# Performance work log

Hardware: AMD Instinct MI355X
Metric: run time of the kernel (lower is better)

The kernel has to match this reference:

```python
"""Hybrid diffusion / flow-matching backbone layer over latent tokens with a context prefix.

Inputs:
  x      (BATCH, SEQ, D_MODEL)      noisy latent tokens, flattened GRID_W-wide grid
  c      (BATCH, D_MODEL)           per-sample conditioning vector (timestep + pooled condition)
  ctx    (BATCH, CTX_LEN, D_MODEL)  context tokens (un-noised prefix, no grid)
  c_ctx  (D_MODEL,)                 learned modulation vector for context tokens
  per-layer weights stacked on a leading DEPTH axis.
Output:
  (BATCH, SEQ, D_MODEL) latent stream after DEPTH layers.

Each layer: macaron half-step SwiGLU -> parallel token mixing (2-D grid Fourier mixing of
one channel-group set || bidirectional chunkwise mLSTM) merged by per-channel sigmoid
gates and one output projection -> second half-step SwiGLU. Every sub-layer uses sandwich
RMSNorm and adaLN shift/scale/gate from SiLU(c) (latent) or SiLU(c_ctx) (context).
"""
import jax, jax.numpy as jnp
from jax import lax

D_MODEL = 1024
BATCH = 4
SEQ = 4096
DEPTH = 1

GRID_W = 64
CTX_LEN = 256
FF_HALF = 2816
F_GROUPS = 4
F_GROUP_DIM = 128
F_WIDTH = F_GROUPS * F_GROUP_DIM
M_HEADS = 4
M_HEAD_DIM = 256
M_WIDTH = M_HEADS * M_HEAD_DIM
CONV_K = 3
CHUNK = 128
N_ADA = 9
EPS = 1e-6

COL_F = 0
COL_Q = COL_F + F_WIDTH
COL_K = COL_Q + M_WIDTH
COL_V = COL_K + M_WIDTH
COL_O = COL_V + M_WIDTH
COL_GATES = COL_O + M_WIDTH
COL_BR = COL_GATES + 4 * M_HEADS
IN_WIDTH = COL_BR + 2 * D_MODEL


def rmsnorm(x, g):
    xf = x.astype(jnp.float32)
    y = xf * lax.rsqrt(jnp.mean(xf * xf, axis=-1, keepdims=True) + EPS)
    return (y * g.astype(jnp.float32)).astype(x.dtype)


def modulate(x, shift, scale):
    return x * (1 + scale) + shift


def ada_params(cvec, w, b):
    m = jax.nn.silu(cvec) @ w + b
    return m.reshape(cvec.shape[0], N_ADA, 1, D_MODEL)


def swiglu(u, w13, w2):
    a, b = jnp.split(u @ w13, 2, axis=-1)
    return (jax.nn.silu(a) * b) @ w2


def half_ffn(h, shift, scale, gate, g_pre, g_post, w13, w2):
    u = modulate(rmsnorm(h, g_pre), shift, scale)
    return h + 0.5 * gate * rmsnorm(swiglu(u, w13, w2), g_post)


def dwconv(x, w, b):
    y = lax.conv_general_dilated(
        x, w[:, None, :].astype(x.dtype), window_strides=(1,),
        padding=[(CONV_K // 2, CONV_K // 2)],
        dimension_numbers=("NWC", "WIO", "NWC"),
        feature_group_count=x.shape[-1])
    return y + b


def to_heads(x):
    B, T, _ = x.shape
    return x.reshape(B, T, M_HEADS, M_HEAD_DIM).transpose(0, 2, 1, 3)


def fourier_latent(xf):
    B, T, _ = xf.shape
    rows = T // GRID_W
    z = xf.astype(jnp.float32).reshape(B, rows, GRID_W, F_GROUPS, F_GROUP_DIM)
    y = jnp.fft.fftn(z, axes=(1, 2, 4), norm="ortho").real
    return y.reshape(B, T, F_WIDTH).astype(xf.dtype)


def fourier_context(xf):
    B, T, _ = xf.shape
    z = xf.astype(jnp.float32).reshape(B, T, F_GROUPS, F_GROUP_DIM)
    y = jnp.fft.fftn(z, axes=(1, 3), norm="ortho").real
    return y.reshape(B, T, F_WIDTH).astype(xf.dtype)


def project(u, w_in, b_in, conv_w, conv_b):
    B, T, _ = u.shape
    p = u @ w_in + b_in
    xf = p[..., COL_F:COL_Q]
    qk = jax.nn.silu(dwconv(p[..., COL_Q:COL_V], conv_w, conv_b))
    q = to_heads(qk[..., :M_WIDTH])
    k = to_heads(qk[..., M_WIDTH:])
    v = to_heads(p[..., COL_V:COL_O])
    o = p[..., COL_O:COL_GATES]
    gates = p[..., COL_GATES:COL_BR].astype(jnp.float32)
    gates = gates.reshape(B, T, 4, M_HEADS).transpose(2, 0, 3, 1)
    gate_pre = (gates[0], jax.nn.log_sigmoid(gates[1]), gates[2], jax.nn.log_sigmoid(gates[3]))
    g_f = p[..., COL_BR:COL_BR + D_MODEL]
    g_m = p[..., COL_BR + D_MODEL:]
    return xf, q, k, v, o, gate_pre, g_f, g_m


def mlstm_scan(q, k, v, li, lf, state):
    """Stabilised chunkwise mLSTM in one direction.
    q,k,v (B,H,T,dh); li = log input gate, lf = log forget gate (B,H,T).
    state = (C (B,H,dk,dv), n (B,H,dk), m (B,H)); true C = C*exp(m)."""
    B, H, T, DK = q.shape
    NC = T // CHUNK

    def chunks(a):
        a = a.astype(jnp.float32).reshape(B, H, NC, CHUNK, *a.shape[3:])
        return jnp.moveaxis(a, 2, 0)

    qc, kc, vc, lic, lfc = map(chunks, (q, k * (DK ** -0.5), v, li, lf))
    lower = jnp.tril(jnp.ones((CHUNK, CHUNK), dtype=bool))

    def step(carry, inp):
        C, n, m = carry
        qx, kx, vx, lix, lfx = inp
        b = jnp.cumsum(lfx, axis=-1)
        dmat = b[..., :, None] - b[..., None, :] + lix[..., None, :]
        dmat = jnp.where(lower, dmat, -jnp.inf)
        inter = b + m[..., None]
        m_t = jnp.maximum(inter, jnp.max(dmat, axis=-1))
        w = jnp.exp(dmat - m_t[..., None])
        a = jnp.exp(inter - m_t)
        s = jnp.einsum("bhtd,bhsd->bhts", qx, kx) * w
        num = a[..., None] * jnp.einsum("bhtd,bhde->bhte", qx, C) + jnp.einsum("bhts,bhse->bhte", s, vx)
        den = a * jnp.einsum("bhtd,bhd->bht", qx, n) + jnp.sum(s, axis=-1)
        h = num / jnp.maximum(jnp.abs(den), jnp.exp(-m_t))[..., None]
        bL = b[..., -1]
        g = bL[..., None] - b + lix
        m_new = jnp.maximum(bL + m, jnp.max(g, axis=-1))
        decay = jnp.exp(bL + m - m_new)
        wk = jnp.exp(g - m_new[..., None])
        C_new = decay[..., None, None] * C + jnp.einsum("bhsd,bhse->bhde", kx * wk[..., None], vx)
        n_new = decay[..., None] * n + jnp.einsum("bhs,bhsd->bhd", wk, kx)
        return (C_new, n_new, m_new), h

    state_out, hs = lax.scan(step, state, (qc, kc, vc, lic, lfc))
    h = jnp.moveaxis(hs, 0, 2).reshape(B, H, T, -1)
    return h.astype(q.dtype), state_out


def bidir_mlstm(q, k, v, gate_pre, state_f, state_b):
    li_f, lf_f, li_b, lf_b = gate_pre
    h_f, s_f = mlstm_scan(q, k, v, li_f, lf_f, state_f)
    flip = lambda a: jnp.flip(a, axis=2)
    h_b, s_b = mlstm_scan(flip(q), flip(k), flip(v), flip(li_b), flip(lf_b), state_b)
    return h_f + flip(h_b), s_f, s_b


def merge(y_fourier, h, o, g_f, g_m, head_g, w_four, w_mproj, w_out):
    B, H, T, dh = h.shape
    hn = rmsnorm(h.transpose(0, 2, 1, 3), head_g.reshape(M_HEADS, M_HEAD_DIM)).reshape(B, T, M_WIDTH)
    hm = jax.nn.sigmoid(o) * hn
    y = jax.nn.sigmoid(g_f) * (y_fourier @ w_four) + jax.nn.sigmoid(g_m) * (hm @ w_mproj)
    return y @ w_out


def token_mixing(h_lat, h_ctx, mod_l, mod_c, g_pre, g_post, w_in, b_in, conv_w, conv_b,
                 head_g, w_four, w_mproj, w_out, update_ctx):
    sh_l, sc_l, gt_l = mod_l
    sh_c, sc_c, gt_c = mod_c
    pl = project(modulate(rmsnorm(h_lat, g_pre), sh_l, sc_l), w_in, b_in, conv_w, conv_b)
    pc = project(modulate(rmsnorm(h_ctx, g_pre), sh_c, sc_c), w_in, b_in, conv_w, conv_b)
    B = h_ctx.shape[0]
    zero = (jnp.zeros((B, M_HEADS, M_HEAD_DIM, M_HEAD_DIM), jnp.float32),
            jnp.zeros((B, M_HEADS, M_HEAD_DIM), jnp.float32),
            jnp.zeros((B, M_HEADS), jnp.float32))
    h_c, s_f, s_b = bidir_mlstm(pc[1], pc[2], pc[3], pc[5], zero, zero)
    h_l, _, _ = bidir_mlstm(pl[1], pl[2], pl[3], pl[5], s_f, s_b)
    out_l = merge(fourier_latent(pl[0]), h_l, pl[4], pl[6], pl[7], head_g, w_four, w_mproj, w_out)
    new_lat = h_lat + gt_l * rmsnorm(out_l, g_post)
    new_ctx = None
    if update_ctx:
        out_c = merge(fourier_context(pc[0]), h_c, pc[4], pc[6], pc[7], head_g, w_four, w_mproj, w_out)
        new_ctx = h_ctx + gt_c * rmsnorm(out_c, g_post)
    return new_lat, new_ctx


def setup_inputs(seed: int = 0) -> dict:
    key = jax.random.key(seed)
    ks = jax.random.split(key, 20)
    nrm = lambda k, shape, s: jax.random.normal(k, shape, jnp.float32) * s
    D = D_MODEL
    b_in = nrm(ks[10], (DEPTH, IN_WIDTH), 0.02)
    f_bias = jnp.linspace(3.0, 6.0, M_HEADS, dtype=jnp.float32)
    b_in = b_in.at[:, COL_GATES + M_HEADS:COL_GATES + 2 * M_HEADS].add(f_bias)
    b_in = b_in.at[:, COL_GATES + 3 * M_HEADS:COL_GATES + 4 * M_HEADS].add(f_bias)
    return {
        "x": nrm(ks[0], (BATCH, SEQ, D), 1.0),
        "c": nrm(ks[1], (BATCH, D), 1.0),
        "ctx": nrm(ks[2], (BATCH, CTX_LEN, D), 1.0),
        "c_ctx": nrm(ks[3], (D,), 1.0),
        "w_ada": nrm(ks[4], (DEPTH, D, N_ADA * D), D ** -0.5),
        "b_ada": nrm(ks[5], (DEPTH, N_ADA * D), 0.02),
        "norm_g": 1.0 + nrm(ks[6], (DEPTH, 6, D), 0.05),
        "w13_a": nrm(ks[7], (DEPTH, D, 2 * FF_HALF), D ** -0.5),
        "w2_a": nrm(ks[8], (DEPTH, FF_HALF, D), FF_HALF ** -0.5),
        "w_in": nrm(ks[9], (DEPTH, D, IN_WIDTH), D ** -0.5),
        "b_in": b_in,
        "conv_w": nrm(ks[11], (DEPTH, CONV_K, 2 * M_WIDTH), CONV_K ** -0.5),
        "conv_b": nrm(ks[12], (DEPTH, 2 * M_WIDTH), 0.02),
        "head_g": 1.0 + nrm(ks[13], (DEPTH, M_WIDTH), 0.05),
        "w_four": nrm(ks[14], (DEPTH, F_WIDTH, D), F_WIDTH ** -0.5),
        "w_mproj": nrm(ks[15], (DEPTH, M_WIDTH, D), M_WIDTH ** -0.5),
        "w_out": nrm(ks[16], (DEPTH, D, D), D ** -0.5),
        "w13_b": nrm(ks[17], (DEPTH, D, 2 * FF_HALF), D ** -0.5),
        "w2_b": nrm(ks[18], (DEPTH, FF_HALF, D), FF_HALF ** -0.5),
    }


def reference(x, c, ctx, c_ctx, w_ada, b_ada, norm_g, w13_a, w2_a, w_in, b_in, conv_w, conv_b,
              head_g, w_four, w_mproj, w_out, w13_b, w2_b):
    h_lat = x
    h_ctx = ctx
    for l in range(DEPTH):
        last = l == DEPTH - 1
        ml = ada_params(c, w_ada[l], b_ada[l])
        mc = ada_params(c_ctx[None], w_ada[l], b_ada[l])
        g = norm_g[l]
        h_lat = half_ffn(h_lat, ml[:, 0], ml[:, 1], ml[:, 2], g[0], g[1], w13_a[l], w2_a[l])
        h_ctx = half_ffn(h_ctx, mc[:, 0], mc[:, 1], mc[:, 2], g[0], g[1], w13_a[l], w2_a[l])
        h_lat, h_ctx_new = token_mixing(
            h_lat, h_ctx, (ml[:, 3], ml[:, 4], ml[:, 5]), (mc[:, 3], mc[:, 4], mc[:, 5]),
            g[2], g[3], w_in[l], b_in[l], conv_w[l], conv_b[l], head_g[l],
            w_four[l], w_mproj[l], w_out[l], not last)
        h_lat = half_ffn(h_lat, ml[:, 6], ml[:, 7], ml[:, 8], g[4], g[5], w13_b[l], w2_b[l])
        if not last:
            h_ctx = half_ffn(h_ctx_new, mc[:, 6], mc[:, 7], mc[:, 8], g[4], g[5], w13_b[l], w2_b[l])
    return h_lat
```

## Files before the change

kernel.hip:

```cpp
#include <hip/hip_runtime.h>
#include <hip/hip_cooperative_groups.h>
#include <cstdio>
#include <cstdint>
namespace cg = cooperative_groups;

#define LAS __attribute__((address_space(3)))
typedef unsigned short bf16;
typedef short bf16x8 __attribute__((ext_vector_type(8)));
typedef float f32x4 __attribute__((ext_vector_type(4)));
typedef float f32x2 __attribute__((ext_vector_type(2)));
typedef unsigned u32x4 __attribute__((ext_vector_type(4)));
typedef unsigned u32x2 __attribute__((ext_vector_type(2)));

constexpr int D = 1024, NB = 4, SEQ = 4096, CTXL = 256, FF = 2816, NH = 4, DH = 256, CH = 128;
constexpr int TLAT = NB * SEQ;
constexpr int TCTX = NB * CTXL;
constexpr int MTOK = TLAT + TCTX;
constexpr int INW = 6672;
constexpr int PLEN = CTXL + SEQ;
constexpr int NCHK = PLEN / CH;
constexpr float EPS = 1e-6f;
constexpr int NTHR = 512, NWAVE = 8;
constexpr int LDS_BYTES = 147456;

constexpr size_t MiB = 1u << 20;
constexpr size_t WS_MOD = 0;
constexpr size_t WS_BAR = 256 * 1024;
constexpr size_t WS_GATES = 512 * 1024;
constexpr size_t WS_TOKSC = 2 * MiB;
constexpr size_t WS_CHSC = 5 * MiB;
constexpr size_t WS_WG = 7 * MiB;
constexpr size_t WS_XCH = 6 * MiB;
constexpr size_t WS_XCNT = WS_BAR + 16 * 1024;
constexpr size_t WS_W13 = 8 * MiB, WS_W2 = 19 * MiB, WS_WIN = 25 * MiB, WS_WFOUR = 38 * MiB, WS_WMPROJ = 40 * MiB, WS_WOUT = 42 * MiB;
constexpr size_t WS_XFT = 8 * MiB;
constexpr size_t WS_U = 44 * MiB;
constexpr size_t WS_U2 = 210 * MiB;
constexpr size_t WS_ACT = 78 * MiB;
constexpr size_t WS_Y1 = 172 * MiB;
constexpr size_t WS_Y1C = 44 * MiB;
constexpr size_t WS_QPRE = 78 * MiB;
constexpr size_t WS_KPRE = 110 * MiB;
constexpr size_t WS_VT = 144 * MiB;
constexpr size_t WS_Q = 178 * MiB;
constexpr size_t WS_UF = 142 * MiB;
constexpr size_t WS_KT = 44 * MiB;
constexpr size_t WS_HF = 78 * MiB, WS_HB = 110 * MiB;
constexpr size_t WS_HM = 174 * MiB;
constexpr size_t DO_TF = 32 * MiB;
constexpr size_t WS_W13B = 44 * MiB, WS_W2B = 55 * MiB;
constexpr size_t WS_TM = 78 * MiB;
constexpr size_t WS_OUTL = 110 * MiB;
constexpr size_t WS_D12 = 110 * MiB;
constexpr size_t WS_ACT2 = 142 * MiB;
constexpr size_t WS_Y3 = 164 * MiB;
constexpr size_t WS_NEED = 256 * MiB;
constexpr size_t DO_D1 = 0, DO_P = 32 * MiB, DO_U3 = 32 * MiB;

constexpr int COL_F = 0, COL_Q = 512, COL_K = 1536, COL_V = 2560, COL_O = 3584, COL_GATES = 4608, COL_GF = 4624, COL_GM = 5648;
constexpr int ROW_Q = 0, ROW_K = 1024, ROW_V = 2048, ROW_F = 3072, ROW_O = 3584, ROW_GF = 4608, ROW_GM = 5632, WIN_ROWS = 6656;

struct Params {
    const float *x, *c, *ctx, *c_ctx, *w_ada, *b_ada, *norm_g, *w13_a, *w2_a, *w_in, *b_in, *conv_w, *conv_b, *head_g, *w_four, *w_mproj, *w_out, *w13_b, *w2_b;
    float* out; unsigned char* ws;
};

typedef __bf16 bf16x2_t __attribute__((ext_vector_type(2)));
__device__ __forceinline__ unsigned f2bf(float f) { return (unsigned)__builtin_bit_cast(unsigned short, (__bf16)f); }
__device__ __forceinline__ unsigned pk2(float lo, float hi) { bf16x2_t v; v[0] = (__bf16)lo; v[1] = (__bf16)hi; return __builtin_bit_cast(unsigned, v); }
__device__ __forceinline__ float bf2f(unsigned b) { return __builtin_bit_cast(float, b << 16); }
__device__ __forceinline__ float bflo(unsigned w) { return __builtin_bit_cast(float, w << 16); }
__device__ __forceinline__ float bfhi(unsigned w) { return __builtin_bit_cast(float, w & 0xffff0000u); }
__device__ __forceinline__ unsigned cvt_pk_bf16(float lo, float hi) { return pk2(lo, hi); }
#define DPP_F(v, ctrl) __builtin_bit_cast(float, __builtin_amdgcn_update_dpp(0, __builtin_bit_cast(int, (v)), (ctrl), 0xf, 0xf, false))
__device__ __forceinline__ float row16_sum(float v) {
    v += DPP_F(v, 0xB1);
    v += DPP_F(v, 0x4E);
    v += DPP_F(v, 0x141);
    v += DPP_F(v, 0x140);
    return v;
}
__device__ __forceinline__ float rlane(float v, int l) { return __builtin_bit_cast(float, __builtin_amdgcn_readlane(__builtin_bit_cast(int, v), l)); }
__device__ __forceinline__ float wave_sum(float v) { v = row16_sum(v); return (rlane(v, 0) + rlane(v, 16)) + (rlane(v, 32) + rlane(v, 48)); }
__device__ __forceinline__ float sigmoidf_(float x) { return __builtin_amdgcn_rcpf(1.0f + __expf(-x)); }
__device__ __forceinline__ float siluf_(float x) { return x * __builtin_amdgcn_rcpf(1.0f + __expf(-x)); }
#define LDS_WAIT() asm volatile("s_waitcnt lgkmcnt(0)" ::: "memory")
#define VM_WAIT() asm volatile("s_waitcnt vmcnt(0)" ::: "memory")

namespace pg8 {
constexpr int BM = 256, BK = 64, HALF = 128, HTB = HALF * BK * 2, STAGE_BYTES = 8 * HTB, NXCD = 8, WGM = 8;
__host__ __device__ __forceinline__ int lds_byte(int r, int c) { const int st = (r >> 4) * 2 + (c >> 5), rr = r & 15, cc = c & 31, ob = rr * 64 + cc * 2; return st * 1024 + (ob ^ (((ob >> 9) & 1) << 5)); }
__host__ __device__ __forceinline__ void stage_rc(int b, int& R, int& C) { const int st = b / 1024, sb = b % 1024, swz = sb ^ (((sb >> 9) & 1) << 5); R = (st >> 1) * 16 + swz / 64; C = (st & 1) * 32 + (swz % 64) / 2; }
__host__ __device__ __forceinline__ int perm32(int rho) { const int n = rho >> 4, i = rho & 15; return 8 * (i >> 2) + 4 * n + (i & 3); }

struct Unit { const char* A; const char* B; int kind, pm, pn, nt, kq; };
struct Seg { const char* A0; const char* B0; int nM, nN, kind, ksplit; };
struct Sched {
    Seg s[4]; int G, c; size_t tstep;
    int ntk;
    __device__ __forceinline__ bool pick(const Seg& sg, long& L, Unit& u) const {
        const int nwg = sg.nM * sg.nN * sg.ksplit;
        if (L >= nwg) { L -= nwg; return false; }
        if (sg.ksplit > 1) { const int tiles = sg.nM * sg.nN, kq = (int)L / tiles, tl = (int)L % tiles; u.pm = tl % sg.nM; u.pn = tl / sg.nM; u.kind = sg.kind;
            const int kt0 = kq * 6 - (kq > 6 ? 2 : 0); u.nt = kq < 6 ? 6 : 4; u.kq = kq;
            u.A = sg.A0 + (size_t)u.pm * tstep + kt0 * 128; u.B = sg.B0 + (size_t)u.pn * tstep + kt0 * 128; return true; }
        u.nt = ntk; u.kq = 0;
        int wgid = (int)L; { const int q = nwg / NXCD, r = nwg % NXCD, xcd = wgid % NXCD, off = wgid / NXCD; wgid = (xcd < r ? xcd * (q + 1) : r * (q + 1) + (xcd - r) * q) + off; }
        const int nig = WGM * sg.nN, gid = wgid / nig, fm = gid * WGM, gsz = (sg.nM - fm) < WGM ? (sg.nM - fm) : WGM;
        u.pm = fm + ((wgid % nig) % gsz); u.pn = (wgid % nig) / gsz; u.kind = sg.kind;
        u.A = sg.A0 + (size_t)u.pm * tstep; u.B = sg.B0 + (size_t)u.pn * tstep; return true;
    }
    __device__ __forceinline__ bool next(int i, Unit& u) const {
        long L = (long)i * G + c;
        if (pick(s[0], L, u)) return true;
        if (pick(s[1], L, u)) return true;
        if (pick(s[2], L, u)) return true;
        if (pick(s[3], L, u)) return true;
        return false;
    }
};

struct SchedY {
    Sched base; const char* Ag; const char* Bg;
    __device__ __forceinline__ bool next(int i, Unit& u) const {
        if (i > 3) return false;
        long L = base.c; Unit t;
        if (i == 0) { base.pick(base.s[1], L, t); u = t; return true; }
        base.pick(base.s[0], L, t);
        if (i == 1) { u = t; return true; }
        u.kind = 0; u.pm = t.pm; u.pn = 2 * t.pn + (i - 2); u.nt = base.ntk; u.kq = 0;
        u.A = Ag + (size_t)u.pm * base.tstep; u.B = Bg + (size_t)u.pn * base.tstep; return true;
    }
};
template <class Epi, class SchedT>
__device__ __forceinline__ void gemm_phase(LAS unsigned char* lds, const int K, const SchedT& S, const Epi& E) {
    int tid_ = threadIdx.x; asm volatile("" : "+v"(tid_));
    const int tid = tid_, wid = __builtin_amdgcn_readfirstlane(tid >> 6), lane = tid & 63, wr = wid >> 2, wc = wid & 3, fr = lane & 15, fq = lane >> 4;
    unsigned voffA[2], voffB[2];
#pragma unroll
    for (int i = 0; i < 2; ++i) { int R, C; stage_rc(tid * 16 + i * 8192, R, C); const int Rb = (R & ~31) + perm32(R & 31);
        voffA[i] = (unsigned)(R * K + C) * 2u; voffB[i] = (unsigned)(Rb * K + C) * 2u; }
    const size_t kstep = (size_t)(BK * 2);
    const size_t hstep = (size_t)HALF * K * 2;
    const unsigned ldsw = (unsigned)wid * 1024u;
    const int aoff = lds_byte(wr * 64 + fr, fq * 8), boff = lds_byte(wc * 32 + fr, fq * 8);
#define PG8_SA(b, h) (((b) * 2 + (h)) * HTB)
#define PG8_SB(b, h) ((4 + (b) * 2 + (h)) * HTB)
#define PG8_STAGE(bufoff, gbase, voff) do { _Pragma("unroll") for (int _i = 0; _i < 2; ++_i) \
        __builtin_amdgcn_global_load_lds((const unsigned*)((const char*)(gbase) + (voff)[_i]), (LAS unsigned*)(lds + (bufoff) + ldsw + _i * 8192), 16, 0, 0); } while (0)
#define PG8_LDA(dst, b, h) do { _Pragma("unroll") for (int m = 0; m < 4; ++m) _Pragma("unroll") for (int k = 0; k < 2; ++k) dst[m][k] = *(const LAS bf16x8*)(lds + PG8_SA(b, h) + aoff + m * 2048 + k * 1024); } while (0)
#define PG8_LDB(dst, b, h) do { _Pragma("unroll") for (int n = 0; n < 2; ++n) _Pragma("unroll") for (int k = 0; k < 2; ++k) dst[n][k] = *(const LAS bf16x8*)(lds + PG8_SB(b, h) + boff + n * 2048 + k * 1024); } while (0)
#define PG8_MMA(ai, bj, At, Bt) do { __builtin_amdgcn_s_setprio(1); _Pragma("unroll") for (int m = 0; m < 4; ++m) _Pragma("unroll") for (int n = 0; n < 2; ++n) _Pragma("unroll") for (int k = 0; k < 2; ++k) \
        acc[ai][bj][m][n] = __builtin_amdgcn_mfma_f32_16x16x32_bf16(Bt[n][k], At[m][k], acc[ai][bj][m][n], 0, 0, 0); __builtin_amdgcn_s_setprio(0); } while (0)
#define PG8_WAIT_V(n) asm volatile("s_waitcnt vmcnt(" #n ")" ::: "memory")
#define PG8_WAIT_L(n) asm volatile("s_waitcnt lgkmcnt(" #n ")" ::: "memory")
#define PG8_BAR __builtin_amdgcn_s_barrier()
#define PG8_SCHED __builtin_amdgcn_sched_barrier(0)
    Unit cur, nxt; int ui = 0;
    if (!S.next(0, cur)) return;
    f32x4 acc[2][2][4][2];
#pragma unroll
    for (int a = 0; a < 2; ++a)
#pragma unroll
        for (int b = 0; b < 2; ++b)
#pragma unroll
            for (int m = 0; m < 4; ++m)
#pragma unroll
                for (int n = 0; n < 2; ++n) acc[a][b][m][n] = (f32x4){0.f, 0.f, 0.f, 0.f};
    bf16x8 At[4][2], B0[2][2], B1[2][2];
    const char* cA = cur.A; const char* cB = cur.B;
    PG8_STAGE(PG8_SB(0, 0), cB, voffB); PG8_STAGE(PG8_SB(0, 1), cB + hstep, voffB); PG8_STAGE(PG8_SA(0, 0), cA, voffA); PG8_STAGE(PG8_SA(0, 1), cA + hstep, voffA);
    if (wr == 1) PG8_BAR;
    PG8_WAIT_V(2); PG8_BAR;
    PG8_STAGE(PG8_SB(1, 0), cB + kstep, voffB); PG8_STAGE(PG8_SA(1, 0), cA + kstep, voffA); PG8_STAGE(PG8_SB(1, 1), cB + hstep + kstep, voffB);
    PG8_WAIT_V(6); PG8_BAR;
    for (;;) {
        const bool has_next = S.next(ui + 1, nxt);
        const char* nA = has_next ? nxt.A : cA; const char* nB = has_next ? nxt.B : cB;
        const int nt = cur.nt;
        for (int t = 0; t < nt; t += 2) {
            const bool last = (t == nt - 2);
            const char* a1 = cA + (size_t)(t + 1) * kstep;
            const char* a2 = last ? nA : cA + (size_t)(t + 2) * kstep; const char* b2 = last ? nB : cB + (size_t)(t + 2) * kstep;
            const char* a3 = a2 + kstep; const char* b3 = b2 + kstep;
            PG8_LDB(B0, 0, 0); PG8_LDB(B1, 0, 1); PG8_SCHED; PG8_LDA(At, 0, 0); PG8_STAGE(PG8_SA(1, 1), a1 + hstep, voffA);
            PG8_WAIT_V(8); PG8_WAIT_L(0); PG8_BAR; PG8_MMA(0, 0, At, B0); PG8_MMA(0, 1, At, B1); PG8_BAR; PG8_SCHED;
            PG8_LDA(At, 0, 1); PG8_STAGE(PG8_SB(0, 0), b2, voffB); PG8_STAGE(PG8_SB(0, 1), b2 + hstep, voffB); PG8_STAGE(PG8_SA(0, 0), a2, voffA);
            PG8_WAIT_V(8); PG8_WAIT_L(0); PG8_BAR; PG8_MMA(1, 0, At, B0); PG8_MMA(1, 1, At, B1); PG8_BAR; PG8_SCHED;
            PG8_LDB(B0, 1, 0); PG8_LDB(B1, 1, 1); PG8_SCHED; PG8_LDA(At, 1, 0); PG8_STAGE(PG8_SA(0, 1), a2 + hstep, voffA);
            PG8_WAIT_V(8); PG8_WAIT_L(0); PG8_BAR; PG8_MMA(0, 0, At, B0); PG8_MMA(0, 1, At, B1); PG8_BAR; PG8_SCHED;
            PG8_LDA(At, 1, 1); PG8_STAGE(PG8_SB(1, 0), b3, voffB); PG8_STAGE(PG8_SB(1, 1), b3 + hstep, voffB); PG8_STAGE(PG8_SA(1, 0), a3, voffA);
            PG8_WAIT_V(8); PG8_WAIT_L(0); PG8_BAR; PG8_MMA(1, 0, At, B0); PG8_MMA(1, 1, At, B1); PG8_BAR; PG8_SCHED;
        }
        if (wr == 0) PG8_BAR;
        { int fr2 = fr, fq2 = fq; asm volatile("" : "+v"(fr2), "+v"(fq2));
          E(acc, cur, wr, wc, fr2, fq2); }
        if (!has_next) break;
#pragma unroll
        for (int a = 0; a < 2; ++a)
#pragma unroll
            for (int b = 0; b < 2; ++b)
#pragma unroll
                for (int m = 0; m < 4; ++m)
#pragma unroll
                    for (int n = 0; n < 2; ++n) acc[a][b][m][n] = (f32x4){0.f, 0.f, 0.f, 0.f};
        cur = nxt; cA = nA; cB = nB; ++ui;
        if (wr == 1) PG8_BAR;
    }
    PG8_WAIT_V(0);
    PG8_BAR;
#undef PG8_SA
#undef PG8_SB
#undef PG8_STAGE
#undef PG8_LDA
#undef PG8_LDB
#undef PG8_MMA
#undef PG8_WAIT_V
#undef PG8_WAIT_L
#undef PG8_BAR
#undef PG8_SCHED
}
}

#define ACC_T const f32x4 (&acc)[2][2][4][2]
template <class T> __device__ __forceinline__ T ldg(const void* base, unsigned boff) { return *(const T*)((const char*)base + boff); }
#ifndef WT_STORES
#define WT_STORES 0
#endif
template <class T> __device__ __forceinline__ void stg(void* base, unsigned boff, const T& v) {
    static_assert(sizeof(T) == 16, "16-byte stores only");
#if WT_STORES
    const __amdgpu_buffer_rsrc_t rs = __builtin_amdgcn_make_buffer_rsrc(base, (short)0, 0x7fffffff, 0x00020000);
    __builtin_amdgcn_raw_buffer_store_b128(__builtin_bit_cast(u32x4, v), rs, boff, 0, 16);
#else
    *(T*)((char*)base + boff) = v;
#endif
}
__device__ __forceinline__ u32x4 pack8(const f32x4& v0, const f32x4& v1) { u32x4 w; w.x = cvt_pk_bf16(v0[0], v0[1]); w.y = cvt_pk_bf16(v0[2], v0[3]); w.z = cvt_pk_bf16(v1[0], v1[1]); w.w = cvt_pk_bf16(v1[2], v1[3]); return w; }
#define ROWGROUPS(ai, m) _Pragma("unroll") for (int ai = 0; ai < 2; ++ai) _Pragma("unroll") for (int m = 0; m < 4; ++m)

struct EpiSwiglu {
    bf16* O;
    __device__ __forceinline__ void operator()(ACC_T, const pg8::Unit& u, int wr, int wc, int fr, int fq) const {
        const unsigned off0 = (unsigned)((u.pm * 256 + wr * 64 + fr) * FF + u.pn * 128 + wc * 32 + 8 * fq) * 2u;
        ROWGROUPS(ai, m) {
            const f32x4 a0 = acc[ai][0][m][0], a1 = acc[ai][0][m][1], b0 = acc[ai][1][m][0], b1 = acc[ai][1][m][1];
            f32x4 h0, h1;
#pragma unroll
            for (int j = 0; j < 4; ++j) { h0[j] = a0[j] * b0[j] * __builtin_amdgcn_rcpf(1.0f + __builtin_amdgcn_exp2f(-a0[j])); h1[j] = a1[j] * b1[j] * __builtin_amdgcn_rcpf(1.0f + __builtin_amdgcn_exp2f(-a1[j])); }
            stg(O, off0 + (unsigned)((ai * 128 + m * 16) * FF * 2), pack8(h0, h1));
        }
    }
};

struct EpiProjA {
    bf16 *Oq, *Ok, *Ovt, *Oxt; const float* b_in; float* G;
    __device__ __forceinline__ void operator()(ACC_T, const pg8::Unit& u, int wr, int wc, int fr, int fq) const {
        const int row0 = u.pm * 256 + wr * 64 + fr, col0 = u.pn * 256 + wc * 32 + 8 * fq;
        if (u.kind == 4) {
            if (wc == 0 && fq < 2) { const f32x4 b0 = ldg<f32x4>(b_in, (unsigned)(COL_GATES + 8 * fq) * 4u), b1 = ldg<f32x4>(b_in, (unsigned)(COL_GATES + 8 * fq + 4) * 4u);
                const unsigned g0 = (unsigned)(row0 * 16 + 8 * fq) * 4u;
                ROWGROUPS(ai, m) { stg(G, g0 + (unsigned)((ai * 128 + m * 16) * 64), acc[ai][0][m][0] + b0); stg(G, g0 + (unsigned)((ai * 128 + m * 16) * 64) + 16, acc[ai][0][m][1] + b1); } }
            return; }
        if (u.kind == 0) {
            const bool isk = u.pn >= 4; if (!isk && u.pm >= TLAT / 256) return;
            bf16* O = isk ? Ok : Oq; const int colq = col0 - (isk ? 1024 : 0); const unsigned boff = (unsigned)((isk ? COL_K : COL_Q) + colq) * 4u;
            const unsigned off0 = (unsigned)(row0 * D + colq) * 2u;
#pragma unroll
            for (int bj = 0; bj < 2; ++bj) {
                const f32x4 bv0 = ldg<f32x4>(b_in, boff + bj * 512), bv1 = ldg<f32x4>(b_in, boff + bj * 512 + 16);
                ROWGROUPS(ai, m) stg(O, off0 + (unsigned)((ai * 128 + m * 16) * D * 2) + bj * 256, pack8(acc[ai][bj][m][0] + bv0, acc[ai][bj][m][1] + bv1));
            }
        } else {
            bf16* O = u.kind == 2 ? Ovt : Oxt; const int ldc = u.kind == 2 ? MTOK : TLAT; const unsigned boff = (unsigned)((u.kind == 2 ? COL_V : COL_F) + row0) * 4u;
            const unsigned off0 = (unsigned)(row0 * ldc + col0) * 2u;
            ROWGROUPS(ai, m) { const float bb = ldg<float>(b_in, boff + (unsigned)((ai * 128 + m * 16) * 4)); const unsigned o = off0 + (unsigned)((ai * 128 + m * 16) * ldc * 2);
#pragma unroll
                for (int bj = 0; bj < 2; ++bj) stg(O, o + bj * 256, pack8(acc[ai][bj][m][0] + bb, acc[ai][bj][m][1] + bb)); }
        }
    }
};
__device__ __forceinline__ void store_bf16_tile(bf16* O, ACC_T, const pg8::Unit& u, int wr, int wc, int fr, int fq) {
    const unsigned off0 = (unsigned)((u.pm * 256 + wr * 64 + fr) * D + u.pn * 256 + wc * 32 + 8 * fq) * 2u;
    ROWGROUPS(ai, m) { const unsigned o = off0 + (unsigned)((ai * 128 + m * 16) * D * 2);
#pragma unroll
        for (int bj = 0; bj < 2; ++bj) stg(O, o + bj * 256, pack8(acc[ai][bj][m][0], acc[ai][bj][m][1])); }
}
struct EpiBf16 { bf16* O; __device__ __forceinline__ void operator()(ACC_T, const pg8::Unit& u, int wr, int wc, int fr, int fq) const { store_bf16_tile(O, acc, u, wr, wc, fr, fq); } };
struct EpiDownA { bf16* Y1; float* Y1C;
    __device__ __forceinline__ void operator()(ACC_T, const pg8::Unit& u, int wr, int wc, int fr, int fq) const {
        if (u.kind == 0) { store_bf16_tile(Y1, acc, u, wr, wc, fr, fq); return; }
        const unsigned off0 = (unsigned)(((u.kq * TCTX + u.pm * 256 + wr * 64 + fr) * D) + u.pn * 256 + wc * 32 + 8 * fq) * 4u;
        ROWGROUPS(ai, m) { const unsigned o = off0 + (unsigned)((ai * 128 + m * 16) * D * 4);
#pragma unroll
            for (int bj = 0; bj < 2; ++bj) { stg(Y1C, o + bj * 512, acc[ai][bj][m][0]); stg(Y1C, o + bj * 512 + 16, acc[ai][bj][m][1]); } }
    }
};
struct EpiX {
    bf16 *HM, *TF; const bf16 *HF, *HB; const float *b_in, *head_g; LAS float* red;
    __device__ __forceinline__ void operator()(ACC_T, const pg8::Unit& u, int wr, int wc, int fr, int fq) const {
        if (u.kind == 1) { store_bf16_tile(TF, acc, u, wr, wc, fr, fq); return; }
        const int col0 = u.pn * 256 + wc * 32 + 8 * fq, rt0 = wr * 64 + fr;
        const unsigned off0 = (unsigned)((u.pm * 256 + rt0) * D + col0) * 2u;
#pragma unroll
        for (int am = 0; am < 4; ++am) { const int ai = am >> 1, mb = (am & 1) * 2;
            u32x4 hp[4][2];
#pragma unroll
            for (int m = mb; m < mb + 2; ++m) { const unsigned o = off0 + (unsigned)((ai * 128 + m * 16) * D * 2); float s = 0.f;
#pragma unroll
                for (int bj = 0; bj < 2; ++bj) { const u32x4 a = ldg<u32x4>(HF, o + bj * 256), b = ldg<u32x4>(HB, o + bj * 256); u32x4 hq;
#pragma unroll
                    for (int q = 0; q < 4; ++q) { const float h0 = bflo(a[q]) + bflo(b[q]), h1 = bfhi(a[q]) + bfhi(b[q]); hq[q] = pk2(h0, h1); const float g0 = bflo(hq[q]), g1 = bfhi(hq[q]); s += g0 * g0 + g1 * g1; }
                    hp[m][bj] = hq; }
                s += __shfl_xor(s, 16); s += __shfl_xor(s, 32);
                if (fq == 0) red[(ai * 128 + m * 16 + rt0) * 4 + wc] = s; }
            LDS_WAIT(); __builtin_amdgcn_s_barrier(); asm volatile("" ::: "memory");
#pragma unroll
            for (int bj = 0; bj < 2; ++bj) {
                const unsigned cb = (unsigned)(col0 + bj * 128) * 4u;
                const f32x4 bo0 = ldg<f32x4>(b_in, COL_O * 4 + cb), bo1 = ldg<f32x4>(b_in, COL_O * 4 + cb + 16), hg0 = ldg<f32x4>(head_g, cb), hg1 = ldg<f32x4>(head_g, cb + 16);
#pragma unroll
                for (int m = mb; m < mb + 2; ++m) { const f32x4 ps = *(const LAS f32x4*)(red + (ai * 128 + m * 16 + rt0) * 4);
                    const float rstd = rsqrtf(((ps[0] + ps[1]) + (ps[2] + ps[3])) * (1.0f / 256.0f) + EPS);
                    const unsigned o = off0 + (unsigned)((ai * 128 + m * 16) * D * 2) + bj * 256;
                    const u32x4 hq = hp[m][bj];
                    const f32x4 v0 = acc[ai][bj][m][0] + bo0, v1 = acc[ai][bj][m][1] + bo1;
                    f32x4 r0, r1;
                    r0[0] = sigmoidf_(v0[0]) * bflo(hq[0]) * rstd * hg0[0]; r0[1] = sigmoidf_(v0[1]) * bfhi(hq[0]) * rstd * hg0[1];
                    r0[2] = sigmoidf_(v0[2]) * bflo(hq[1]) * rstd * hg0[2]; r0[3] = sigmoidf_(v0[3]) * bfhi(hq[1]) * rstd * hg0[3];
                    r1[0] = sigmoidf_(v1[0]) * bflo(hq[2]) * rstd * hg1[0]; r1[1] = sigmoidf_(v1[1]) * bfhi(hq[2]) * rstd * hg1[1];
                    r1[2] = sigmoidf_(v1[2]) * bflo(hq[3]) * rstd * hg1[2]; r1[3] = sigmoidf_(v1[3]) * bfhi(hq[3]) * rstd * hg1[3];
                    stg(HM, o, pack8(r0, r1)); } }
            asm volatile("" ::: "memory");
        }
    }
};
struct EpiY {
    bf16 *TF, *TM; const float* b_in;
    __device__ __forceinline__ void operator()(ACC_T, const pg8::Unit& u, int wr, int wc, int fr, int fq) const {
        if (u.kind == 1) { store_bf16_tile(TM, acc, u, wr, wc, fr, fq); return; }
        if (u.kind == 2) { store_bf16_tile(TF, acc, u, wr, wc, fr, fq); return; }
        const int ch0 = u.pn * 128 + wc * 32 + 8 * fq;
        const unsigned off0 = (unsigned)((u.pm * 256 + wr * 64 + fr) * D + ch0) * 2u;
        const f32x4 bf0 = ldg<f32x4>(b_in, (unsigned)(COL_GF + ch0) * 4u), bf1 = ldg<f32x4>(b_in, (unsigned)(COL_GF + ch0) * 4u + 16);
        const f32x4 bm0 = ldg<f32x4>(b_in, (unsigned)(COL_GM + ch0) * 4u), bm1 = ldg<f32x4>(b_in, (unsigned)(COL_GM + ch0) * 4u + 16);
#pragma unroll
        for (int am = 0; am < 4; ++am) { const int ai = am >> 1, mb = (am & 1) * 2;
            u32x4 tq[4], tmq[4];
#pragma unroll
            for (int m = mb; m < mb + 2; ++m) { const unsigned o = off0 + (unsigned)((ai * 128 + m * 16) * D * 2); tq[m] = ldg<u32x4>(TF, o); tmq[m] = ldg<u32x4>(TM, o); }
#pragma unroll
            for (int m = mb; m < mb + 2; ++m) { const unsigned o = off0 + (unsigned)((ai * 128 + m * 16) * D * 2);
                const u32x4 t = tq[m], tm = tmq[m];
                const f32x4 f0 = acc[ai][0][m][0] + bf0, f1 = acc[ai][0][m][1] + bf1, g0 = acc[ai][1][m][0] + bm0, g1 = acc[ai][1][m][1] + bm1;
                f32x4 r0, r1;
                r0[0] = sigmoidf_(f0[0]) * bflo(t[0]) + sigmoidf_(g0[0]) * bflo(tm[0]); r0[1] = sigmoidf_(f0[1]) * bfhi(t[0]) + sigmoidf_(g0[1]) * bfhi(tm[0]);
                r0[2] = sigmoidf_(f0[2]) * bflo(t[1]) + sigmoidf_(g0[2]) * bflo(tm[1]); r0[3] = sigmoidf_(f0[3]) * bfhi(t[1]) + sigmoidf_(g0[3]) * bfhi(tm[1]);
                r1[0] = sigmoidf_(f1[0]) * bflo(t[2]) + sigmoidf_(g1[0]) * bflo(tm[2]); r1[1] = sigmoidf_(f1[1]) * bfhi(t[2]) + sigmoidf_(g1[1]) * bfhi(tm[2]);
                r1[2] = sigmoidf_(f1[2]) * bflo(t[3]) + sigmoidf_(g1[2]) * bflo(tm[3]); r1[3] = sigmoidf_(f1[3]) * bfhi(t[3]) + sigmoidf_(g1[3]) * bfhi(tm[3]);
                stg(TM, o, pack8(r0, r1)); }
            asm volatile("" ::: "memory"); }
    }
};

struct PanelRms {
    float* xbuf; unsigned* cnt;
    __device__ __forceinline__ void run(const f32x4 (&v)[2][2][4][2], const pg8::Unit& u, int wr, int wc, int fr, int fq, LAS float* Pt, LAS float* S, int wid, int lane) const {
        ROWGROUPS(ai, m) { float s = 0.f;
#pragma unroll
            for (int bj = 0; bj < 2; ++bj)
#pragma unroll
                for (int n = 0; n < 2; ++n) { const f32x4 x = v[ai][bj][m][n]; s += (x[0] * x[0] + x[1] * x[1]) + (x[2] * x[2] + x[3] * x[3]); }
            s += __shfl_xor(s, 16); s += __shfl_xor(s, 32);
            if (fq == 0) Pt[(ai * 128 + wr * 64 + m * 16 + fr) * 4 + wc] = s; }
        LDS_WAIT(); __builtin_amdgcn_s_barrier(); asm volatile("" ::: "memory");
        const int row = wid * 32 + (lane & 31);
        if (lane < 32) { const f32x4 a = *(const LAS f32x4*)(Pt + row * 4);
            __hip_atomic_store(xbuf + (size_t)(u.pm * 256 + row) * 4 + u.pn, (a[0] + a[1]) + (a[2] + a[3]), __ATOMIC_RELAXED, __HIP_MEMORY_SCOPE_AGENT); }
        asm volatile("s_waitcnt vmcnt(0)" ::: "memory");
        if (lane == 0) __hip_atomic_fetch_add(cnt + 64 * u.pm, 1u, __ATOMIC_RELAXED, __HIP_MEMORY_SCOPE_AGENT);
        if (wid == 0) { unsigned sp = 0;
            while ((unsigned)__builtin_amdgcn_readfirstlane(__hip_atomic_load(cnt + 64 * u.pm, __ATOMIC_RELAXED, __HIP_MEMORY_SCOPE_AGENT)) < 32u) { __builtin_amdgcn_s_sleep(2); if (++sp > (1u << 22)) break; }
            __builtin_amdgcn_fence(__ATOMIC_ACQUIRE, "agent"); }
        asm volatile("s_waitcnt vmcnt(0) lgkmcnt(0)" ::: "memory"); __builtin_amdgcn_s_barrier(); asm volatile("" ::: "memory");
        if (lane < 32) { const float* sl = xbuf + (size_t)(u.pm * 256 + row) * 4; float t = 0.f;
#pragma unroll
            for (int k = 0; k < 4; ++k) t += __hip_atomic_load(sl + k, __ATOMIC_RELAXED, __HIP_MEMORY_SCOPE_AGENT);
            S[row] = rsqrtf(t * (1.0f / 1024.0f) + EPS); }
        LDS_WAIT(); __builtin_amdgcn_s_barrier(); asm volatile("" ::: "memory");
    }
};
struct EpiFinal {
    const float *x, *g5, *mod; const bf16* D12; float* out; PanelRms st; LAS float* tab;
    __device__ __forceinline__ void operator()(ACC_T, const pg8::Unit& u, int wr, int wc, int fr, int fq) const {
        const int wid = wr * 4 + wc, lane = fq * 16 + fr; LAS float* S = tab + 1024;
        st.run(acc, u, wr, wc, fr, fq, tab, S, wid, lane);
        const int col0 = u.pn * 256 + wc * 32 + 8 * fq, rt0 = wr * 64 + fr, v = (u.pm * 256) >> 12;
        const unsigned e0 = (unsigned)((u.pm * 256 + rt0) * D + col0);
        const float* gate = mod + (size_t)v * 9216 + 8 * 1024;
#pragma unroll
        for (int bj = 0; bj < 2; ++bj) {
            const unsigned cb = (unsigned)(col0 + bj * 128) * 4u;
            f32x4 g0 = ldg<f32x4>(g5, cb), g1 = ldg<f32x4>(g5, cb + 16); const f32x4 t0 = ldg<f32x4>(gate, cb), t1 = ldg<f32x4>(gate, cb + 16);
            g0 = g0 * t0 * 0.5f; g1 = g1 * t1 * 0.5f;
            ROWGROUPS(ai, m) { const float rs = S[ai * 128 + m * 16 + rt0]; const unsigned e = e0 + (unsigned)((ai * 128 + m * 16) * D) + bj * 128;
                const f32x4 x0 = ldg<f32x4>(x, e * 4u), x1 = ldg<f32x4>(x, e * 4u + 16); const u32x4 dd = ldg<u32x4>(D12, e * 2u);
                f32x4 o0, o1;
                o0[0] = x0[0] + bflo(dd[0]); o0[1] = x0[1] + bfhi(dd[0]); o0[2] = x0[2] + bflo(dd[1]); o0[3] = x0[3] + bfhi(dd[1]);
                o1[0] = x1[0] + bflo(dd[2]); o1[1] = x1[1] + bfhi(dd[2]); o1[2] = x1[2] + bflo(dd[3]); o1[3] = x1[3] + bfhi(dd[3]);
                o0 = o0 + acc[ai][bj][m][0] * rs * g0; o1 = o1 + acc[ai][bj][m][1] * rs * g1;
                stg(out, e * 4u, o0); stg(out, e * 4u + 16, o1);
                asm volatile("" ::: "memory"); } }
    }
};
struct EpiMix {
    const float *x, *g3, *g4, *mod; const bf16* D1; bf16 *D12, *U3; PanelRms st1, st2; LAS float* tab;
    __device__ __forceinline__ void operator()(f32x4 (&acc)[2][2][4][2], const pg8::Unit& u, int wr, int wc, int fr, int fq) const {
        const int wid = wr * 4 + wc, lane = fq * 16 + fr; LAS float* S = tab + 1024;
        st1.run(acc, u, wr, wc, fr, fq, tab, S, wid, lane);
        const int col0 = u.pn * 256 + wc * 32 + 8 * fq, rt0 = wr * 64 + fr, v = (u.pm * 256) >> 12;
        const unsigned e0 = (unsigned)((u.pm * 256 + rt0) * D + col0);
        const float* mv = mod + (size_t)v * 9216;
#pragma unroll
        for (int bj = 0; bj < 2; ++bj) {
            const unsigned cb = (unsigned)(col0 + bj * 128) * 4u;
            f32x4 g0 = ldg<f32x4>(g3, cb), g1 = ldg<f32x4>(g3, cb + 16); const f32x4 t0 = ldg<f32x4>(mv + 5 * 1024, cb), t1 = ldg<f32x4>(mv + 5 * 1024, cb + 16);
            g0 = g0 * t0; g1 = g1 * t1;
            ROWGROUPS(ai, m) { const float rs = S[ai * 128 + m * 16 + rt0]; const unsigned e = e0 + (unsigned)((ai * 128 + m * 16) * D) + bj * 128;
                const u32x4 dd = ldg<u32x4>(D1, e * 2u);
                f32x4 d0, d1;
                d0[0] = bflo(dd[0]); d0[1] = bfhi(dd[0]); d0[2] = bflo(dd[1]); d0[3] = bfhi(dd[1]); d1[0] = bflo(dd[2]); d1[1] = bfhi(dd[2]); d1[2] = bflo(dd[3]); d1[3] = bfhi(dd[3]);
                d0 = d0 + acc[ai][bj][m][0] * rs * g0; d1 = d1 + acc[ai][bj][m][1] * rs * g1;
                const u32x4 pk = pack8(d0, d1); stg(D12, e * 2u, pk);
                const f32x4 x0 = ldg<f32x4>(x, e * 4u), x1 = ldg<f32x4>(x, e * 4u + 16);
                f32x4 h0, h1;
                h0[0] = x0[0] + bflo(pk[0]); h0[1] = x0[1] + bfhi(pk[0]); h0[2] = x0[2] + bflo(pk[1]); h0[3] = x0[3] + bfhi(pk[1]);
                h1[0] = x1[0] + bflo(pk[2]); h1[1] = x1[1] + bfhi(pk[2]); h1[2] = x1[2] + bflo(pk[3]); h1[3] = x1[3] + bfhi(pk[3]);
                acc[ai][bj][m][0] = h0; acc[ai][bj][m][1] = h1;
                asm volatile("" ::: "memory"); } }
        st2.run(acc, u, wr, wc, fr, fq, tab, S, wid, lane);
#pragma unroll
        for (int bj = 0; bj < 2; ++bj) {
            const unsigned cb = (unsigned)(col0 + bj * 128) * 4u;
            f32x4 g0 = ldg<f32x4>(g4, cb), g1 = ldg<f32x4>(g4, cb + 16); const f32x4 c0 = ldg<f32x4>(mv + 7 * 1024, cb), c1 = ldg<f32x4>(mv + 7 * 1024, cb + 16);
            const f32x4 s0 = ldg<f32x4>(mv + 6 * 1024, cb), s1 = ldg<f32x4>(mv + 6 * 1024, cb + 16);
            g0 = g0 * (c0 + 1.0f); g1 = g1 * (c1 + 1.0f);
            ROWGROUPS(ai, m) { const float rs = S[ai * 128 + m * 16 + rt0]; const unsigned e = e0 + (unsigned)((ai * 128 + m * 16) * D) + bj * 128;
                stg(U3, e * 2u, pack8(acc[ai][bj][m][0] * rs * g0 + s0, acc[ai][bj][m][1] * rs * g1 + s1)); } }
    }
};

struct Frame { LAS unsigned char* lds; int tid, lane, wave, gw, ngw; };

__device__ __forceinline__ void transpose_item(const float* W, int K, int Nsrc, bf16* WT, int dst_row0, int src_col0, int k0, LAS float* scr, int lane, float scale = 1.0f) {
    float tv[32];
    { const float* wp = W + (size_t)(k0 + (lane >> 5)) * Nsrc + src_col0 + (lane & 31);
#pragma unroll
      for (int i = 0; i < 32; ++i) tv[i] = __builtin_nontemporal_load(wp + (size_t)(2 * i) * Nsrc); }
#pragma unroll
    for (int i = 0; i < 32; ++i) scr[(2 * i + (lane >> 5)) * 33 + (lane & 31)] = tv[i] * scale;
    LDS_WAIT(); asm volatile("" ::: "memory");
    const int c = lane & 7;
#pragma unroll
    for (int j = 0; j < 4; ++j) { const int n = (lane >> 3) + 8 * j; const LAS float* s = scr + (8 * c) * 33 + n;
        u32x4 o; o.x = pk2(s[0 * 33], s[1 * 33]); o.y = pk2(s[2 * 33], s[3 * 33]); o.z = pk2(s[4 * 33], s[5 * 33]); o.w = pk2(s[6 * 33], s[7 * 33]);
        *(u32x4*)(WT + (size_t)(dst_row0 + n) * K + k0 + 8 * c) = o; }
    LDS_WAIT(); asm volatile("" ::: "memory");
}
__device__ __forceinline__ void conv_w13(const Frame& F, const float* w13, bf16* dst, int it0, int its) {
    LAS float* scr = (LAS float*)(F.lds + F.wave * 16384);
    for (int it = it0 + F.gw; it < it0 + its; it += F.ngw) { const int r = it, kb = r / 176, nb = r % 176, n0 = 32 * nb, j = n0 >> 8, s = (n0 >> 7) & 1, i0 = n0 & 127;
        transpose_item(w13, D, 2 * FF, dst, n0, s * FF + 128 * j + i0, 64 * kb, scr, F.lane, s ? 0.6931471805599453f : 1.4426950408889634f); }
}
__device__ __forceinline__ void conv_plain(const Frame& F, const float* W, int K, int N, bf16* dst, int it0, int its) {
    LAS float* scr = (LAS float*)(F.lds + F.wave * 16384);
    const int nblk = N / 32;
    for (int it = it0 + F.gw; it < it0 + its; it += F.ngw) { const int r = it, kb = r / nblk, nb = r % nblk;
        transpose_item(W, K, N, dst, 32 * nb, 32 * nb, 64 * kb, scr, F.lane); }
}
__device__ __forceinline__ int win_src_col(int n0) {
    if (n0 < ROW_K) return COL_Q + n0;
    if (n0 < ROW_V) return COL_K + (n0 - ROW_K);
    if (n0 < ROW_F) return COL_V + (n0 - ROW_V);
    if (n0 < ROW_O) return COL_F + (n0 - ROW_F);
    if (n0 < ROW_GF) return COL_O + (n0 - ROW_O);
    { const int r = n0 - ROW_GF, j = r >> 8, sg = (r >> 7) & 1, i0 = r & 127; return (sg ? COL_GM : COL_GF) + 128 * j + i0; }
}
__device__ __forceinline__ void conv_win(const Frame& F, const float* w_in, bf16* dst, int it0, int its) {
    LAS float* scr = (LAS float*)(F.lds + F.wave * 16384);
    constexpr int nblk = WIN_ROWS / 32;
    for (int it = it0 + F.gw; it < it0 + its; it += F.ngw) { const int r = it, kb = r / nblk, nb = r % nblk;
        transpose_item(w_in, D, INW, dst, 32 * nb, win_src_col(32 * nb), 64 * kb, scr, F.lane); }
}

__device__ __forceinline__ void ada_phase(const Frame& F, const Params& p) {
    LAS float* sc = (LAS float*)F.lds;
    LAS float* part = sc + 5 * 1024;
    float* mod = (float*)(p.ws + WS_MOD);
    for (int i = F.tid; i < 5 * 1024; i += NTHR) { const int v = i >> 10, k = i & 1023; const float cv = v < 4 ? p.c[v * 1024 + k] : p.c_ctx[k]; sc[i] = siluf_(cv); }
    __syncthreads();
    for (int tile = blockIdx.x; tile < 144; tile += gridDim.x) {
        const int col = 64 * tile + F.lane;
        float a0 = 0.f, a1 = 0.f, a2 = 0.f, a3 = 0.f, a4 = 0.f;
#pragma unroll 32
        for (int it = 0; it < 128; ++it) { const int k = 128 * F.wave + it; const float w = __builtin_nontemporal_load(p.w_ada + (size_t)k * 9216 + col);
            a0 += sc[k] * w; a1 += sc[1024 + k] * w; a2 += sc[2048 + k] * w; a3 += sc[3072 + k] * w; a4 += sc[4096 + k] * w; }
        { LAS float* pp = part + F.wave * 320 + F.lane; pp[0] = a0; pp[64] = a1; pp[128] = a2; pp[192] = a3; pp[256] = a4; }
        __syncthreads();
        if (F.tid < 320) { float s = 0.f;
#pragma unroll
            for (int w = 0; w < 8; ++w) s += part[w * 320 + F.tid];
            const int v = F.tid >> 6, cc = 64 * tile + (F.tid & 63); mod[v * 9216 + cc] = s + p.b_ada[cc]; }
        __syncthreads();
    }
}
__device__ __forceinline__ void wfour_phase(const Frame& F, const Params& p) {
    LAS float* ct = (LAS float*)(F.lds + 32768);
    if (F.tid < 128) ct[F.tid] = cosf((float)F.tid * (6.283185307179586f / 128.0f));
    __syncthreads();
    bf16* WF = (bf16*)(p.ws + WS_WFOUR);
    for (int task = blockIdx.x * NTHR + F.tid; task < 1024 * 128; task += gridDim.x * NTHR) {
        const int n = task & 1023, jg = task >> 10, i = jg >> 1, pq = jg & 1, f0 = 8 * i, g = f0 >> 7, ch0 = f0 & 127;
        float a[8];
#pragma unroll
        for (int t = 0; t < 8; ++t) a[t] = 0.f;
        const float* wp = p.w_four + (size_t)(g * 128) * 1024 + n;
        const int sh = pq ? 96 : 0;
#pragma unroll 8
        for (int k3 = 0; k3 < 128; ++k3) { const float w = wp[(size_t)k3 * 1024];
#pragma unroll
            for (int t = 0; t < 8; ++t) a[t] += ct[(k3 * (ch0 + t) + sh) & 127] * w; }
        const float scl = pq ? -0.08838834764831845f : 0.08838834764831845f;
        u32x4 o; o.x = pk2(a[0] * scl, a[1] * scl); o.y = pk2(a[2] * scl, a[3] * scl); o.z = pk2(a[4] * scl, a[5] * scl); o.w = pk2(a[6] * scl, a[7] * scl);
        *(u32x4*)(WF + (size_t)n * 1024 + 8 * jg) = o;
    }
    __syncthreads();
}

struct Row { f32x4 v[4]; };
__device__ __forceinline__ Row ld_row_f32(const float* r, int lane) { Row o; const f32x4* q = (const f32x4*)r + lane;
#pragma unroll
    for (int j = 0; j < 4; ++j) o.v[j] = q[64 * j]; return o; }
__device__ __forceinline__ Row ld_row_bf16(const bf16* r, int lane) { Row o; const u32x2* q = (const u32x2*)r + lane;
#pragma unroll
    for (int j = 0; j < 4; ++j) { const u32x2 w = q[64 * j]; o.v[j] = (f32x4){bflo(w.x), bfhi(w.x), bflo(w.y), bfhi(w.y)}; } return o; }
__device__ __forceinline__ void st_row_bf16(bf16* r, int lane, const Row& a) { u32x2* q = (u32x2*)r + lane;
#pragma unroll
    for (int j = 0; j < 4; ++j) { u32x2 w; w.x = pk2(a.v[j][0], a.v[j][1]); w.y = pk2(a.v[j][2], a.v[j][3]); q[64 * j] = w; } }
__device__ __forceinline__ void st_row_f32(float* r, int lane, const Row& a) { f32x4* q = (f32x4*)r + lane;
#pragma unroll
    for (int j = 0; j < 4; ++j) q[64 * j] = a.v[j]; }
__device__ __forceinline__ float row_rstd(const Row& a) { float s = 0.f;
#pragma unroll
    for (int j = 0; j < 4; ++j) s += (a.v[j][0] * a.v[j][0] + a.v[j][1] * a.v[j][1]) + (a.v[j][2] * a.v[j][2] + a.v[j][3] * a.v[j][3]);
    return rsqrtf(wave_sum(s) * (1.0f / 1024.0f) + EPS); }
__device__ __forceinline__ Row round_bf16(const Row& a) { Row o;
#pragma unroll
    for (int j = 0; j < 4; ++j)
#pragma unroll
        for (int e = 0; e < 4; ++e) o.v[j][e] = bf2f(f2bf(a.v[j][e]));
    return o; }
__device__ __forceinline__ Row modnorm2(const Row& h, const Row& gs, const Row& sh) {
    const float rs = row_rstd(h); Row o;
#pragma unroll
    for (int j = 0; j < 4; ++j) o.v[j] = h.v[j] * rs * gs.v[j] + sh.v[j];
    return o; }
__device__ __forceinline__ Row gated_norm2(const Row& y, const Row& gg) {
    const float rs = row_rstd(y); Row o;
#pragma unroll
    for (int j = 0; j < 4; ++j) o.v[j] = y.v[j] * rs * gg.v[j];
    return o; }
__device__ __forceinline__ Row rmul(const Row& a, const Row& b) { Row o;
#pragma unroll
    for (int j = 0; j < 4; ++j) o.v[j] = a.v[j] * b.v[j]; return o; }
__device__ __forceinline__ Row rmul1p(const Row& g, const Row& sc) { Row o;
#pragma unroll
    for (int j = 0; j < 4; ++j) o.v[j] = g.v[j] * (sc.v[j] + 1.0f); return o; }
__device__ __forceinline__ Row rscale(const Row& a, float c) { Row o;
#pragma unroll
    for (int j = 0; j < 4; ++j) o.v[j] = a.v[j] * c; return o; }
__device__ __forceinline__ Row radd(const Row& a, const Row& b) { Row o;
#pragma unroll
    for (int j = 0; j < 4; ++j) o.v[j] = a.v[j] + b.v[j]; return o; }
__device__ __forceinline__ const float* modp(const Params& p, int v, int i) { return (const float*)(p.ws + WS_MOD) + (size_t)v * 9216 + i * 1024; }
__device__ __forceinline__ const float* xrow(const Params& p, int r) { return r < TLAT ? p.x + (size_t)r * D : p.ctx + (size_t)(r - TLAT) * D; }
__device__ __forceinline__ int rowvar(int r) { return r < TLAT ? (r >> 12) : 4; }

__device__ __forceinline__ int row_of(const Frame& F, int it) {
    const int per = F.ngw >> 2, nl = (SEQ + per - 1) / per;
    if (it < nl) { const int rl = (F.gw >> 2) + it * per; if (rl < SEQ) return (F.gw & 3) * SEQ + rl; it = nl; }
    const int rc = F.gw + (it - nl) * F.ngw; return rc < TCTX ? TLAT + rc : -1;
}
__device__ __forceinline__ int lat_row(const Frame& F, int k) { const int rl = (F.gw >> 2) + k * (F.ngw >> 2); return rl < SEQ ? (F.gw & 3) * SEQ + rl : -1; }
__device__ __forceinline__ void phase_u1(const Frame& F, const Params& p) {
    bf16* U = (bf16*)(p.ws + WS_U);
    { const int v = F.gw & 3; const Row gs = rmul1p(ld_row_f32(p.norm_g, F.lane), ld_row_f32(modp(p, v, 1), F.lane)), sh = ld_row_f32(modp(p, v, 0), F.lane);
      for (int k0 = 0; lat_row(F, k0) >= 0; k0 += 4) { Row xr[4]; int rr[4];
#pragma unroll
          for (int q = 0; q < 4; ++q) { rr[q] = lat_row(F, k0 + q); if (rr[q] >= 0) xr[q] = ld_row_f32(p.x + (size_t)rr[q] * D, F.lane); }
#pragma unroll
          for (int q = 0; q < 4; ++q) if (rr[q] >= 0) st_row_bf16(U + (size_t)rr[q] * D, F.lane, modnorm2(xr[q], gs, sh)); } }
    { const Row gs = rmul1p(ld_row_f32(p.norm_g, F.lane), ld_row_f32(modp(p, 4, 1), F.lane)), sh = ld_row_f32(modp(p, 4, 0), F.lane);
      for (int rc = F.gw; rc < TCTX; rc += F.ngw) st_row_bf16(U + (size_t)(TLAT + rc) * D, F.lane, modnorm2(ld_row_f32(p.ctx + (size_t)rc * D, F.lane), gs, sh)); }
}
__device__ __forceinline__ void phase_post_ffn_a(const Frame& F, const Params& p) {
    bf16* U = (bf16*)(p.ws + WS_U2); bf16* D1 = (bf16*)((unsigned char*)p.out + DO_D1); const bf16* Y1 = (const bf16*)(p.ws + WS_Y1);
    { const int v = F.gw & 3; const Row gg = rscale(rmul(ld_row_f32(p.norm_g + 1 * D, F.lane), ld_row_f32(modp(p, v, 2), F.lane)), 0.5f);
      const Row gs = rmul1p(ld_row_f32(p.norm_g + 2 * D, F.lane), ld_row_f32(modp(p, v, 4), F.lane)), sh = ld_row_f32(modp(p, v, 3), F.lane);
      for (int k0 = 0; lat_row(F, k0) >= 0; k0 += 4) { Row xr[4], yr[4]; int rr[4];
#pragma unroll
          for (int q = 0; q < 4; ++q) { rr[q] = lat_row(F, k0 + q); if (rr[q] >= 0) { yr[q] = ld_row_bf16(Y1 + (size_t)rr[q] * D, F.lane); xr[q] = ld_row_f32(p.x + (size_t)rr[q] * D, F.lane); } }
#pragma unroll
          for (int q = 0; q < 4; ++q) if (rr[q] >= 0) { const Row dl = round_bf16(gated_norm2(yr[q], gg)); st_row_bf16(D1 + (size_t)rr[q] * D, F.lane, dl);
              st_row_bf16(U + (size_t)rr[q] * D, F.lane, modnorm2(radd(xr[q], dl), gs, sh)); } } }
    { const Row gg = rscale(rmul(ld_row_f32(p.norm_g + 1 * D, F.lane), ld_row_f32(modp(p, 4, 2), F.lane)), 0.5f);
      const Row gs = rmul1p(ld_row_f32(p.norm_g + 2 * D, F.lane), ld_row_f32(modp(p, 4, 4), F.lane)), sh = ld_row_f32(modp(p, 4, 3), F.lane);
      for (int rc = F.gw; rc < TCTX; rc += F.ngw) { const float* yc = (const float*)(p.ws + WS_Y1C) + (size_t)rc * D;
          Row y = radd(radd(ld_row_f32(yc, F.lane), ld_row_f32(yc + (size_t)TCTX * D, F.lane)), radd(ld_row_f32(yc + (size_t)2 * TCTX * D, F.lane), ld_row_f32(yc + (size_t)3 * TCTX * D, F.lane)));
          y = radd(y, radd(radd(ld_row_f32(yc + (size_t)4 * TCTX * D, F.lane), ld_row_f32(yc + (size_t)5 * TCTX * D, F.lane)), radd(ld_row_f32(yc + (size_t)6 * TCTX * D, F.lane), ld_row_f32(yc + (size_t)7 * TCTX * D, F.lane))));
          const Row dl = round_bf16(gated_norm2(y, gg));
          st_row_bf16(U + (size_t)(TLAT + rc) * D, F.lane, modnorm2(radd(ld_row_f32(p.ctx + (size_t)rc * D, F.lane), dl), gs, sh)); } }
}
__device__ __forceinline__ void phase_u2_again(const Frame& F, const Params& p) {
    bf16* U = (bf16*)(p.ws + WS_U); const bf16* D1 = (const bf16*)((unsigned char*)p.out + DO_D1);
    const int v = F.gw & 3; const Row gs = rmul1p(ld_row_f32(p.norm_g + 2 * D, F.lane), ld_row_f32(modp(p, v, 4), F.lane)), sh = ld_row_f32(modp(p, v, 3), F.lane);
    for (int k0 = 0; lat_row(F, k0) >= 0; k0 += 4) { Row xr[4], dr[4]; int rr[4];
#pragma unroll
        for (int q = 0; q < 4; ++q) { rr[q] = lat_row(F, k0 + q); if (rr[q] >= 0) { xr[q] = ld_row_f32(p.x + (size_t)rr[q] * D, F.lane); dr[q] = ld_row_bf16(D1 + (size_t)rr[q] * D, F.lane); } }
#pragma unroll
        for (int q = 0; q < 4; ++q) if (rr[q] >= 0) st_row_bf16(U + (size_t)rr[q] * D, F.lane, modnorm2(radd(xr[q], dr[q]), gs, sh)); }
}

constexpr int SQK_STRIDE = 544;
constexpr int M1_SQ = 0, M1_SK = 128 * SQK_STRIDE, M1_TAB = 2 * 128 * SQK_STRIDE;
__device__ __forceinline__ float logsigmoidf_(float x) { return fminf(x, 0.f) - log1pf(__expf(-fabsf(x))); }

__device__ __forceinline__ void m1_item(const Frame& F, const Params& p, int bh, int cp) {
    const int b = bh >> 2, h = bh & 3; const bool is_lat = cp >= 2;
    const int seqlen = is_lat ? SEQ : CTXL, t0 = is_lat ? CH * (cp - 2) : CH * cp, rowbase = is_lat ? b * SEQ : TLAT + b * CTXL, pbase = CH * cp;
    const bf16* QPRE = (const bf16*)(p.ws + WS_QPRE); const bf16* KPRE = (const bf16*)(p.ws + WS_KPRE);
    LAS unsigned char* sQ = F.lds + M1_SQ; LAS unsigned char* sK = F.lds + M1_SK; LAS float* tab = (LAS float*)(F.lds + M1_TAB);
    const int lane = F.lane, w = F.wave, fr = lane & 15, fq = lane >> 4;
    {
        const int ch = 8 * (F.tid & 31), rb = 8 * (F.tid >> 5);
#define M1_CONV(SRC, CCH, SCALE, DST) do { \
        float w0[8], w1[8], w2[8], bb[8]; \
        _Pragma("unroll") for (int e = 0; e < 8; ++e) { const int cc = (CCH) + h * 256 + ch + e; w0[e] = p.conv_w[cc]; w1[e] = p.conv_w[2048 + cc]; w2[e] = p.conv_w[4096 + cc]; bb[e] = p.conv_b[cc]; } \
        u32x4 xr[10]; const bf16* base = (SRC) + (size_t)(rowbase + t0 + rb) * D + h * 256 + ch; \
        _Pragma("unroll") for (int i = 0; i < 10; ++i) { const int sq = t0 + rb + i - 1; xr[i] = (sq >= 0 && sq < seqlen) ? *(const u32x4*)(base + (ptrdiff_t)(i - 1) * D) : (u32x4){0u, 0u, 0u, 0u}; } \
        _Pragma("unroll") for (int i = 0; i < 8; ++i) { float o[8]; \
            _Pragma("unroll") for (int q = 0; q < 4; ++q) { \
                const float y0 = w0[2 * q] * bflo(xr[i][q]) + w1[2 * q] * bflo(xr[i + 1][q]) + w2[2 * q] * bflo(xr[i + 2][q]) + bb[2 * q]; \
                const float y1 = w0[2 * q + 1] * bfhi(xr[i][q]) + w1[2 * q + 1] * bfhi(xr[i + 1][q]) + w2[2 * q + 1] * bfhi(xr[i + 2][q]) + bb[2 * q + 1]; \
                o[2 * q] = siluf_(y0) * (SCALE); o[2 * q + 1] = siluf_(y1) * (SCALE); } \
            u32x4 wv; wv.x = pk2(o[0], o[1]); wv.y = pk2(o[2], o[3]); wv.z = pk2(o[4], o[5]); wv.w = pk2(o[6], o[7]); \
            *(LAS u32x4*)((DST) + (rb + i) * SQK_STRIDE + ch * 2) = wv; } } while (0)
        M1_CONV(KPRE, 1024, 0.0625f, sK);
        if (is_lat) M1_CONV(QPRE, 0, 1.0f, sQ);
#undef M1_CONV
    }
    if (w < 2) {
        const int dir = w; const float* G = (const float*)(p.ws + WS_GATES);
        const int i0 = 2 * lane, i1 = 2 * lane + 1, ta = dir ? 127 - i0 : i0, tb = dir ? 127 - i1 : i1;
        const float li0 = G[(size_t)(rowbase + t0 + ta) * 16 + dir * 8 + h], li1 = G[(size_t)(rowbase + t0 + tb) * 16 + dir * 8 + h];
        const float lf0 = logsigmoidf_(G[(size_t)(rowbase + t0 + ta) * 16 + dir * 8 + 4 + h]), lf1 = logsigmoidf_(G[(size_t)(rowbase + t0 + tb) * 16 + dir * 8 + 4 + h]);
        float ps = lf0 + lf1;
#pragma unroll
        for (int o = 1; o < 64; o <<= 1) { const float v = __shfl_up(ps, o); if (lane >= o) ps += v; }
        const float ex = ps - (lf0 + lf1), b0 = ex + lf0, b1 = ex + lf0 + lf1;
        const float r0 = li0 - b0, r1 = li1 - b1;
        float pm = fmaxf(r0, r1);
#pragma unroll
        for (int o = 1; o < 64; o <<= 1) { const float v = __shfl_up(pm, o); if (lane >= o) pm = fmaxf(pm, v); }
        const float pmex = __shfl_up(pm, 1); const float m0 = lane ? fmaxf(pmex, r0) : r0, m1 = pm;
        LAS float* tb_ = tab + dir * 384;
        tb_[ta] = b0; tb_[128 + ta] = r0; tb_[256 + ta] = m0; tb_[tb] = b1; tb_[128 + tb] = r1; tb_[256 + tb] = m1;
        float* TS = (float*)(p.ws + WS_TOKSC) + ((size_t)(dir * 16 + bh) * PLEN + pbase) * 4;
        TS[ta * 4 + 0] = b0; TS[ta * 4 + 1] = li0; TS[ta * 4 + 2] = b0 + m0; TS[tb * 4 + 0] = b1; TS[tb * 4 + 1] = li1; TS[tb * 4 + 2] = b1 + m1;
        if (lane == 63) { float* CS = (float*)(p.ws + WS_CHSC) + ((size_t)(dir * 16 + bh) * NCHK + cp) * 2; CS[0] = b1; CS[1] = b1 + m1; }
    }
    __syncthreads();
    {
        u32x4* KT = (u32x4*)(p.ws + WS_KT) + ((size_t)bh * NCHK + cp) * 4096;
        const int d = F.tid & 255, sgp = F.tid >> 8;
#pragma unroll
        for (int it = 0; it < 8; ++it) { const int sg = 2 * it + sgp; unsigned short e[8];
#pragma unroll
            for (int j = 0; j < 8; ++j) e[j] = *(const LAS unsigned short*)(sK + (8 * sg + j) * SQK_STRIDE + d * 2);
            u32x4 o; o.x = e[0] | ((unsigned)e[1] << 16); o.y = e[2] | ((unsigned)e[3] << 16); o.z = e[4] | ((unsigned)e[5] << 16); o.w = e[6] | ((unsigned)e[7] << 16);
            KT[((((d >> 5) * 2 + ((d >> 4) & 1)) * 4 + (sg >> 2)) * 64) + (sg & 3) * 16 + (d & 15)] = o; }
        if (is_lat) { u32x4* Q = (u32x4*)(p.ws + WS_Q) + ((size_t)bh * 32 + (cp - 2)) * 4096;
#pragma unroll
            for (int it = 0; it < 8; ++it) { const int piece = F.tid + 512 * it, row = piece >> 5, c16 = piece & 31;
                Q[((row >> 4) * 8 + (c16 >> 2)) * 64 + (c16 & 3) * 16 + (row & 15)] = *(const LAS u32x4*)(sQ + row * SQK_STRIDE + c16 * 16); } }
    }
    if (is_lat) {
        bf16x8 bq[8];
#pragma unroll
        for (int k = 0; k < 8; ++k) bq[k] = *(const LAS bf16x8*)(sQ + (16 * w + fr) * SQK_STRIDE + (32 * k + 8 * fq) * 2);
        f32x4 acc[8];
        { bf16x8 ac[8], an[8];
#pragma unroll
          for (int k = 0; k < 8; ++k) ac[k] = *(const LAS bf16x8*)(sK + fr * SQK_STRIDE + (32 * k + 8 * fq) * 2);
#pragma unroll
          for (int mt = 0; mt < 8; ++mt) { acc[mt] = (f32x4){0.f, 0.f, 0.f, 0.f};
            if (mt < 7) {
#pragma unroll
                for (int k = 0; k < 8; ++k) an[k] = *(const LAS bf16x8*)(sK + (16 * (mt + 1) + fr) * SQK_STRIDE + (32 * k + 8 * fq) * 2); }
#pragma unroll
            for (int k = 0; k < 8; ++k) acc[mt] = __builtin_amdgcn_mfma_f32_16x16x32_bf16(ac[k], bq[k], acc[mt], 0, 0, 0);
#pragma unroll
            for (int k = 0; k < 8; ++k) ac[k] = an[k]; } }
        const int t = 16 * w + fr, c = cp - 2;
        bf16* P = (bf16*)((unsigned char*)p.out + DO_P);
#pragma unroll
        for (int dir = 0; dir < 2; ++dir) {
            const LAS float* tb_ = tab + dir * 384; const float mx = tb_[256 + t]; float dsum = 0.f;
            unsigned char* pblk = (unsigned char*)(P + ((size_t)(dir * 16 + bh) * 32 + c) * 128 * 128);
#pragma unroll
            for (int mt = 0; mt < 8; ++mt) { const int s0 = 16 * mt + 4 * fq; const f32x4 rs = *(const LAS f32x4*)(tb_ + 128 + s0); float pv[4];
#pragma unroll
                for (int r = 0; r < 4; ++r) { const int s = s0 + r; const bool valid = dir ? (s >= t) : (s <= t);
                    const float wgt = valid ? __expf(fminf(rs[r] - mx, 0.f)) : 0.f; pv[r] = bf2f(f2bf(acc[mt][r] * wgt)); dsum += pv[r]; }
                u32x2 o; o.x = pk2(pv[0], pv[1]); o.y = pk2(pv[2], pv[3]); const int s8 = 2 * mt + (fq >> 1);
                *(u32x2*)(pblk + ((w * 4 + (s8 >> 2)) * 64 + (s8 & 3) * 16 + fr) * 16 + (fq & 1) * 8) = o; }
            dsum += __shfl_xor(dsum, 16); dsum += __shfl_xor(dsum, 32);
            if (fq == 0) ((float*)(p.ws + WS_TOKSC))[((size_t)(dir * 16 + bh) * PLEN + pbase + t) * 4 + 3] = dsum;
        }
    }
    __syncthreads();
}

constexpr int FO_TAB = 131072;
__device__ __forceinline__ int fo_off(int R, int r) { return R * 128 + ((((r >> 3) ^ ((R >> 1) & 7))) << 4) + (r & 7) * 2; }
__device__ __forceinline__ void fourier_item(const Frame& F, const Params& p, int item) {
    const int b = item >> 6, i = item & 63; const int lane = F.lane, w = F.wave, fr = lane & 15, fq = lane >> 4;
    LAS unsigned char* sPQ = F.lds; LAS float* ct = (LAS float*)(F.lds + FO_TAB);
    if (F.tid < 64) ct[F.tid] = cosf((float)F.tid * (6.283185307179586f / 64.0f));
    __syncthreads();
    const bf16* XT = (const bf16*)(p.ws + WS_XFT);
    {
        const bf16* xrow_ = XT + (size_t)(8 * i + w) * TLAT + b * SEQ;
        bf16x8 xv[4][2];
#pragma unroll
        for (int nt = 0; nt < 4; ++nt) { const int r = 16 * nt + fr; xv[nt][0] = *(const bf16x8*)(xrow_ + r * 64 + 8 * fq); xv[nt][1] = *(const bf16x8*)(xrow_ + r * 64 + 32 + 8 * fq); }
#pragma unroll 1
        for (int mt = 0; mt < 8; ++mt) {
            bf16x8 WA[2];
#pragma unroll
            for (int k = 0; k < 2; ++k) { const int kc = (16 * mt + fr) & 63, sh = (mt >> 2) * 48; bf16x8 v;
#pragma unroll
                for (int j = 0; j < 8; ++j) { const int c = 32 * k + 8 * fq + j; v[j] = (short)f2bf(ct[(kc * c + sh) & 63]); }
                WA[k] = v; }
#pragma unroll
            for (int nt = 0; nt < 4; ++nt) { const int r = 16 * nt + fr; f32x4 a = (f32x4){0.f, 0.f, 0.f, 0.f};
                a = __builtin_amdgcn_mfma_f32_16x16x32_bf16(WA[0], xv[nt][0], a, 0, 0, 0); a = __builtin_amdgcn_mfma_f32_16x16x32_bf16(WA[1], xv[nt][1], a, 0, 0, 0);
#pragma unroll
                for (int rg = 0; rg < 4; ++rg) { const int kcp = 16 * mt + 4 * fq + rg; *(LAS unsigned short*)(sPQ + fo_off(kcp * 8 + w, r)) = (unsigned short)f2bf(a[rg]); } } }
    }
    __syncthreads();
    {
        bf16x8 WB[4];
        const int kr = (16 * w + fr) & 63, half = w >> 2;
#pragma unroll
        for (int ks = 0; ks < 4; ++ks) { const int pq = ks >> 1; unsigned short e[8];
#pragma unroll
            for (int j = 0; j < 8; ++j) { const int r = 32 * (ks & 1) + 8 * fq + j;
                float v; if (half == pq) v = ct[(kr * r) & 63]; else { v = ct[(kr * r + 48) & 63]; if (half == 0) v = -v; }
                e[j] = (unsigned short)f2bf(v * 0.015625f); }
            bf16x8 v; v[0] = (short)e[0]; v[1] = (short)e[1]; v[2] = (short)e[2]; v[3] = (short)e[3]; v[4] = (short)e[4]; v[5] = (short)e[5]; v[6] = (short)e[6]; v[7] = (short)e[7]; WB[ks] = v; }
        bf16* UF = (bf16*)(p.ws + WS_UF) + (size_t)(b * SEQ + (16 * (w & 3) + fr) * 64) * D + 16 * i + 8 * half + 4 * (fq & 1);
#pragma unroll 4
        for (int nt = 0; nt < 32; ++nt) { f32x4 a = (f32x4){0.f, 0.f, 0.f, 0.f};
#pragma unroll
            for (int ks = 0; ks < 4; ++ks) { const int R = (ks >> 1) * 512 + 16 * nt + fr, q = 4 * (ks & 1) + fq;
                const bf16x8 bb = *(const LAS bf16x8*)(sPQ + R * 128 + ((q ^ ((R >> 1) & 7)) << 4));
                a = __builtin_amdgcn_mfma_f32_16x16x32_bf16(bb, WB[ks], a, 0, 0, 0); }
            u32x2 o; o.x = pk2(a[0], a[1]); o.y = pk2(a[2], a[3]);
            *(u32x2*)(UF + (size_t)(2 * nt + (fq >> 1)) * D) = o; }
    }
    __syncthreads();
}

constexpr int M2_CT = 0, M2_CTB = 48 * 544, M2_VT = 2 * M2_CTB, M2_VTB = 32 * 288, M2_VW = M2_VT + 2 * M2_VTB, M2_VWB = 48 * 288, M2_TAB = M2_VW + 2 * M2_VWB, M2_TABB = 5 * 512, M2_SC = M2_TAB + 3 * M2_TABB, M2_HS = M2_SC + 1024;
struct M2Step { int cp, is_lat, p0, tl0, tokrow0; };
__device__ __forceinline__ M2Step m2_step(int dir, int b, int j) {
    M2Step s; const int jj = j < NCHK ? j : NCHK - 1;
    s.cp = dir ? (jj == 0 ? 1 : (jj == 1 ? 0 : 35 - jj)) : jj; s.is_lat = s.cp >= 2; s.p0 = CH * s.cp; s.tl0 = s.is_lat ? CH * (s.cp - 2) : 0;
    s.tokrow0 = s.is_lat ? b * SEQ + s.tl0 : TLAT + b * CTXL + CH * s.cp; return s;
}
__device__ __forceinline__ void m2_stream(const Frame& F, const Params& p, int sid) {
    const int x = sid & 7, jj_ = sid >> 3, gl = jj_ >> 3, slice = jj_ & 7, g = x + 8 * gl, dir = g >> 4, bh = g & 15, b = bh >> 2, h = bh & 3;
    int tid = F.tid; asm volatile("" : "+v"(tid)); const int lane = tid & 63, w = F.wave, fr = lane & 15, fq = lane >> 4, wa = w & 3, tr = tid & 255;
    const bool roleA = w < 4;
    LAS unsigned char* L = F.lds;
    LAS float* smst = (LAS float*)(L + M2_SC); LAS float* smnw = smst + 34; LAS float* sdec = smst + 68; LAS float* scs = smst + 102;
    const float* TS = (const float*)(p.ws + WS_TOKSC) + (size_t)(dir * 16 + bh) * PLEN * 4;
    const float* CS = (const float*)(p.ws + WS_CHSC) + (size_t)(dir * 16 + bh) * NCHK * 2;
    const bf16* VT = (const bf16*)(p.ws + WS_VT) + (size_t)(h * 256 + slice * 32 + (tr >> 4)) * MTOK + 8 * (tr & 15);
    const bf16x8* KT = (const bf16x8*)(p.ws + WS_KT) + (size_t)bh * NCHK * 4096 + wa * 1024 + lane;
    const bf16x8* Q = (const bf16x8*)(p.ws + WS_Q) + (size_t)bh * 32 * 4096 + wa * 1024 + lane;
    const bf16x8* P = (const bf16x8*)((const unsigned char*)p.out + DO_P) + (size_t)(dir * 16 + bh) * 32 * 2048 + wa * 512 + lane;
    bf16* H = (bf16*)(p.ws + (dir ? WS_HB : WS_HF)) + (size_t)(b * SEQ) * D + h * 256 + slice * 32;
    for (int i = tid; i < M2_TAB / 4; i += NTHR) ((LAS unsigned*)L)[i] = 0u;
    if (tid < 2 * NCHK) scs[tid] = CS[tid];
    __syncthreads();
    if (tid == 0) { float m = 0.f;
        for (int j = 0; j < NCHK; ++j) { const M2Step st = m2_step(dir, b, j); const float bL = scs[st.cp * 2], gmax = scs[st.cp * 2 + 1];
            const float mn = fmaxf(bL + m, gmax); smst[j] = m; smnw[j] = mn; sdec[j] = __expf(bL + m - mn); m = mn; } }
    __syncthreads();
#define M2_TABLES(jj, stp, sc) do { if (tr < 128 && (jj) < NCHK) { LAS float* tb_ = (LAS float*)(L + M2_TAB + ((jj) % 3) * M2_TABB); const float bL = scs[(stp).cp * 2], mst_ = smst[jj], mnw_ = smnw[jj]; \
        tb_[512 + tr] = __expf(fminf(bL - (sc)[0] + (sc)[1] - mnw_, 0.f)); \
        const float mt_ = fmaxf((sc)[0] + mst_, (sc)[2]); const float c_ = __expf((sc)[2] - mt_); \
        *(LAS f32x4*)(tb_ + 4 * tr) = (f32x4){__expf((sc)[0] + mst_ - mt_), c_, c_ * (sc)[3], __expf(-mt_)}; } } while (0)
#define M2_VSTAGE(jj, va, vb) do { if ((jj) < NCHK) { const LAS float* tb_ = (const LAS float*)(L + M2_TAB + ((jj) % 3) * M2_TABB); const int e = tr >> 4, sg = tr & 15; \
        const f32x4 wa_ = *(const LAS f32x4*)(tb_ + 512 + 8 * sg), wb_ = *(const LAS f32x4*)(tb_ + 516 + 8 * sg); u32x4 o_; \
        *(LAS u32x4*)(L + M2_VT + ((jj) & 1) * M2_VTB + e * 288 + sg * 16) = (va); *(LAS u32x4*)(L + M2_VT + ((jj) & 1) * M2_VTB + (e + 16) * 288 + sg * 16) = (vb); \
        o_[0] = pk2(bflo((va)[0]) * wa_[0], bfhi((va)[0]) * wa_[1]); o_[1] = pk2(bflo((va)[1]) * wa_[2], bfhi((va)[1]) * wa_[3]); o_[2] = pk2(bflo((va)[2]) * wb_[0], bfhi((va)[2]) * wb_[1]); o_[3] = pk2(bflo((va)[3]) * wb_[2], bfhi((va)[3]) * wb_[3]); \
        *(LAS u32x4*)(L + M2_VW + ((jj) & 1) * M2_VWB + e * 288 + sg * 16) = o_; \
        o_[0] = pk2(bflo((vb)[0]) * wa_[0], bfhi((vb)[0]) * wa_[1]); o_[1] = pk2(bflo((vb)[1]) * wa_[2], bfhi((vb)[1]) * wa_[3]); o_[2] = pk2(bflo((vb)[2]) * wb_[0], bfhi((vb)[2]) * wb_[1]); o_[3] = pk2(bflo((vb)[3]) * wb_[2], bfhi((vb)[3]) * wb_[3]); \
        *(LAS u32x4*)(L + M2_VW + ((jj) & 1) * M2_VWB + (e + 16) * 288 + sg * 16) = o_; \
        if (tr < 16) { u32x4 o2; o2[0] = pk2(wa_[0], wa_[1]); o2[1] = pk2(wa_[2], wa_[3]); o2[2] = pk2(wb_[0], wb_[1]); o2[3] = pk2(wb_[2], wb_[3]); \
            *(LAS u32x4*)(L + M2_VW + ((jj) & 1) * M2_VWB + 32 * 288 + tr * 16) = o2; } } } while (0)
#define M2_LDQ(QQ, st) do { const bf16x8* q_ = Q + (size_t)((st).is_lat ? (st).cp - 2 : 0) * 4096; _Pragma("unroll") for (int k = 0; k < 8; ++k) { (QQ)[0][k] = q_[k * 64]; (QQ)[1][k] = q_[(8 + k) * 64]; } } while (0)
#define M2_LDP(st) do { const bf16x8* p_ = P + (size_t)((st).is_lat ? (st).cp - 2 : 0) * 2048; _Pragma("unroll") for (int k = 0; k < 4; ++k) { pa[0][k] = p_[k * 64]; pa[1][k] = p_[(4 + k) * 64]; } } while (0)
#define M2_LDK(KK, st) do { const bf16x8* k_ = KT + (size_t)(st).cp * 4096; _Pragma("unroll") for (int mt = 0; mt < 4; ++mt) _Pragma("unroll") for (int k = 0; k < 4; ++k) (KK)[mt][k] = k_[(mt * 4 + k) * 64]; } while (0)
    const M2Step s0 = m2_step(dir, b, 0), s1 = m2_step(dir, b, 1);
    if (!roleA) { const f32x4 t0 = *(const f32x4*)(TS + (size_t)(s0.p0 + (tr & 127)) * 4), t1 = *(const f32x4*)(TS + (size_t)(s1.p0 + (tr & 127)) * 4);
        M2_TABLES(0, s0, t0); M2_TABLES(1, s1, t1); }
    __syncthreads();
    if (!roleA) { const u32x4 v0a = *(const u32x4*)(VT + s0.tokrow0), v0b = *(const u32x4*)(VT + (size_t)16 * MTOK + s0.tokrow0); M2_VSTAGE(0, v0a, v0b); }
    if (roleA) {
        bf16x8 qa[2][2][8], pa[2][4];
        M2_LDQ(qa[0], s0); M2_LDP(s0);
        __syncthreads();
        for (int jj = 0; jj < NCHK; jj += 2) {
#pragma unroll
          for (int u = 0; u < 2; ++u) { const int j = jj + u;
            const M2Step sj = m2_step(dir, b, j), sn = m2_step(dir, b, j + 1);
            M2_LDQ(qa[u ^ 1], sn);
            if (j > 0) { const M2Step sp = m2_step(dir, b, j - 1);
                if (sp.is_lat) {
#pragma unroll
                    for (int i2 = 0; i2 < 2; ++i2) { const int pc = tr + 256 * i2; const u32x4 hv = *(const LAS u32x4*)(L + M2_HS + ((j - 1) & 1) * 8192 + pc * 16);
                        *(u32x4*)(H + (size_t)(sp.tl0 + (pc >> 2)) * D + (pc & 3) * 8) = hv; } } }
            if (sj.is_lat) {
                const LAS unsigned char* sCT = L + M2_CT + (j & 1) * M2_CTB; const LAS unsigned char* sVT = L + M2_VT + (j & 1) * M2_VTB;
                const LAS float* tb = (const LAS float*)(L + M2_TAB + (j % 3) * M2_TABB);
                f32x4 aI[2][3], aA[2][2];
#pragma unroll
                for (int mt = 0; mt < 2; ++mt) {
#pragma unroll
                    for (int nt = 0; nt < 3; ++nt) aI[mt][nt] = (f32x4){0.f, 0.f, 0.f, 0.f};
                    aA[mt][0] = (f32x4){0.f, 0.f, 0.f, 0.f}; aA[mt][1] = (f32x4){0.f, 0.f, 0.f, 0.f}; }
                bf16x8 bc[3], bn[3];
#pragma unroll
                for (int nt = 0; nt < 3; ++nt) bc[nt] = *(const LAS bf16x8*)(sCT + (16 * nt + fr) * 544 + (8 * fq) * 2);
#pragma unroll
                for (int k = 0; k < 8; ++k) {
                    if (k < 7) {
#pragma unroll
                        for (int nt = 0; nt < 3; ++nt) bn[nt] = *(const LAS bf16x8*)(sCT + (16 * nt + fr) * 544 + (32 * (k + 1) + 8 * fq) * 2); }
#pragma unroll
                    for (int nt = 0; nt < 3; ++nt) {
                        aI[0][nt] = __builtin_amdgcn_mfma_f32_16x16x32_bf16(qa[u][0][k], bc[nt], aI[0][nt], 0, 0, 0);
                        aI[1][nt] = __builtin_amdgcn_mfma_f32_16x16x32_bf16(qa[u][1][k], bc[nt], aI[1][nt], 0, 0, 0); }
#pragma unroll
                    for (int nt = 0; nt < 3; ++nt) bc[nt] = bn[nt]; }
                { bf16x8 vc[2], vn2[2];
#pragma unroll
                  for (int nt = 0; nt < 2; ++nt) vc[nt] = *(const LAS bf16x8*)(sVT + (16 * nt + fr) * 288 + (8 * fq) * 2);
#pragma unroll
                  for (int k = 0; k < 4; ++k) {
                    if (k < 3) {
#pragma unroll
                        for (int nt = 0; nt < 2; ++nt) vn2[nt] = *(const LAS bf16x8*)(sVT + (16 * nt + fr) * 288 + (32 * (k + 1) + 8 * fq) * 2); }
#pragma unroll
                    for (int nt = 0; nt < 2; ++nt) {
                        aA[0][nt] = __builtin_amdgcn_mfma_f32_16x16x32_bf16(pa[0][k], vc[nt], aA[0][nt], 0, 0, 0);
                        aA[1][nt] = __builtin_amdgcn_mfma_f32_16x16x32_bf16(pa[1][k], vc[nt], aA[1][nt], 0, 0, 0); }
                    vc[0] = vn2[0]; vc[1] = vn2[1]; } }
                M2_LDP(sn);
                LAS unsigned short* sH = (LAS unsigned short*)(L + M2_HS + (j & 1) * 8192);
#pragma unroll
                for (int mt = 0; mt < 2; ++mt)
#pragma unroll
                    for (int rg = 0; rg < 4; ++rg) { const int t = 32 * wa + 16 * mt + 4 * fq + rg;
                        const float qn_ = __shfl(aI[mt][2][rg], lane & 48);
                        const f32x4 tv = *(const LAS f32x4*)(tb + 4 * t);
                        const float inv = __builtin_amdgcn_rcpf(fmaxf(fabsf(tv[0] * qn_ + tv[2]), tv[3]));
                        const unsigned hp = pk2((tv[0] * aI[mt][0][rg] + tv[1] * aA[mt][0][rg]) * inv, (tv[0] * aI[mt][1][rg] + tv[1] * aA[mt][1][rg]) * inv);
                        sH[t * 32 + fr] = (unsigned short)hp; sH[t * 32 + 16 + fr] = (unsigned short)(hp >> 16); }
            } else { M2_LDP(sn); }
            __syncthreads();
          }
        }
        { const M2Step sp = m2_step(dir, b, NCHK - 1);
          if (sp.is_lat) {
#pragma unroll
            for (int i2 = 0; i2 < 2; ++i2) { const int pc = tr + 256 * i2; const u32x4 hv = *(const LAS u32x4*)(L + M2_HS + ((NCHK - 1) & 1) * 8192 + pc * 16);
                *(u32x4*)(H + (size_t)(sp.tl0 + (pc >> 2)) * D + (pc & 3) * 8) = hv; } } }
    } else {
        bf16x8 ka[2][4][4];
        f32x4 accC[4][3];
#pragma unroll
        for (int mt = 0; mt < 4; ++mt)
#pragma unroll
            for (int nt = 0; nt < 3; ++nt) accC[mt][nt] = (f32x4){0.f, 0.f, 0.f, 0.f};
        M2_LDK(ka[0], s0);
        u32x4 vna = *(const u32x4*)(VT + s1.tokrow0), vnb = *(const u32x4*)(VT + (size_t)16 * MTOK + s1.tokrow0);
        f32x4 tn2 = *(const f32x4*)(TS + (size_t)(m2_step(dir, b, 2).p0 + (tr & 127)) * 4);
        __syncthreads();
        for (int jj = 0; jj < NCHK; jj += 2) {
#pragma unroll
          for (int u = 0; u < 2; ++u) { const int j = jj + u;
            const M2Step sn = m2_step(dir, b, j + 1), sn2 = m2_step(dir, b, j + 2);
            M2_LDK(ka[u ^ 1], sn);
            const LAS unsigned char* sVW = L + M2_VW + (j & 1) * M2_VWB; const float dec = sdec[j];
            const u32x4 vxa = *(const u32x4*)(VT + sn2.tokrow0), vxb = *(const u32x4*)(VT + (size_t)16 * MTOK + sn2.tokrow0);
            const f32x4 tn3 = *(const f32x4*)(TS + (size_t)(m2_step(dir, b, j + 3).p0 + (tr & 127)) * 4);
#pragma unroll
            for (int mt = 0; mt < 4; ++mt)
#pragma unroll
                for (int nt = 0; nt < 3; ++nt) accC[mt][nt] = accC[mt][nt] * dec;
            { bf16x8 wc[3], wn[3];
#pragma unroll
              for (int nt = 0; nt < 3; ++nt) wc[nt] = *(const LAS bf16x8*)(sVW + (16 * nt + fr) * 288 + (8 * fq) * 2);
#pragma unroll
              for (int k = 0; k < 4; ++k) {
                if (k < 3) {
#pragma unroll
                    for (int nt = 0; nt < 3; ++nt) wn[nt] = *(const LAS bf16x8*)(sVW + (16 * nt + fr) * 288 + (32 * (k + 1) + 8 * fq) * 2); }
#pragma unroll
                for (int nt = 0; nt < 3; ++nt)
#pragma unroll
                    for (int mt = 0; mt < 4; ++mt) accC[mt][nt] = __builtin_amdgcn_mfma_f32_16x16x32_bf16(ka[u][mt][k], wc[nt], accC[mt][nt], 0, 0, 0);
#pragma unroll
                for (int nt = 0; nt < 3; ++nt) wc[nt] = wn[nt]; } }
            { LAS unsigned char* dCT = L + M2_CT + ((j + 1) & 1) * M2_CTB;
#pragma unroll
              for (int mt = 0; mt < 4; ++mt)
#pragma unroll
                for (int nt = 0; nt < 3; ++nt) { u32x2 o; o.x = pk2(accC[mt][nt][0], accC[mt][nt][1]); o.y = pk2(accC[mt][nt][2], accC[mt][nt][3]);
                    *(LAS u32x2*)(dCT + (16 * nt + fr) * 544 + (64 * wa + 16 * mt + 4 * fq) * 2) = o; } }
            M2_VSTAGE(j + 1, vna, vnb);
            M2_TABLES(j + 2, sn2, tn2);
            vna = vxa; vnb = vxb; tn2 = tn3;
            __syncthreads();
          }
        }
    }
    __syncthreads();
#undef M2_LDQ
#undef M2_LDP
#undef M2_LDK
#undef M2_TABLES
#undef M2_VSTAGE
}

#define XB_TMO      128
#define XB_XCNT(j)  (256  + 64 * (j))
#define XB_XSUB(j)  (1280 + 64 * (j))
#define XB_XGEN(j)  (2304 + 64 * (j))
#define XB_TOP      3328
#define XB_TOPGEN   3392
#define XB_SPIN_CAP (1u << 22)
__device__ __forceinline__ unsigned xb_ld(unsigned* p)              { return __hip_atomic_load(p, __ATOMIC_RELAXED, __HIP_MEMORY_SCOPE_AGENT); }
__device__ __forceinline__ unsigned xb_add(unsigned* p, unsigned v) { return __hip_atomic_fetch_add(p, v, __ATOMIC_RELAXED, __HIP_MEMORY_SCOPE_AGENT); }
__device__ __forceinline__ unsigned xb_xcc_id() { return (unsigned)__builtin_amdgcn_s_getreg((3 << 11) | 20) & 0xFu; }
#define XB_SPIN(cond, bar) do { unsigned _sp = 0; while (cond) { __builtin_amdgcn_s_sleep(1); \
    if ((++_sp & 255u) == 0u) { if (xb_ld(&(bar)[XB_TMO])) break; if (_sp > XB_SPIN_CAP) { atomicAdd(&(bar)[XB_TMO], 1u); break; } } } } while (0)
struct XcdBarrier { unsigned* bar; unsigned x; volatile LAS unsigned* st; };
__device__ __forceinline__ XcdBarrier xcd_barrier_post(unsigned* bar, volatile LAS unsigned* st) {
    XcdBarrier b; b.bar = bar; b.x = xb_xcc_id(); b.st = st;
    if (threadIdx.x == 0) (void)xb_add(&bar[XB_XCNT(b.x)], 1u);
    return b;
}
__device__ __forceinline__ void xcd_barrier_complete(unsigned* bar, unsigned x, unsigned& nloc, unsigned& nx) {
    const unsigned G = gridDim.x * gridDim.y * gridDim.z;
    unsigned sum, cnt, mine, sp = 0u;
    for (;;) {
        sum = 0u; cnt = 0u; mine = 0u;
#pragma unroll
        for (unsigned j = 0; j < 16; ++j) { const unsigned c = xb_ld(&bar[XB_XCNT(j)]); sum += c; cnt += (c > 0u) ? 1u : 0u; mine = (j == x) ? c : mine; }
        if (sum == G) break;
        __builtin_amdgcn_s_sleep(1);
        if ((++sp & 255u) == 0u) { if (xb_ld(&bar[XB_TMO])) break; if (sp > XB_SPIN_CAP) { atomicAdd(&bar[XB_TMO], 1u); break; } }
    }
    nloc = mine > 0u ? mine : 1u; nx = cnt > 0u ? cnt : 1u;
}
__device__ __forceinline__ void xcd_barrier(const XcdBarrier& b) {
    asm volatile("s_waitcnt vmcnt(0)" ::: "memory");
    __syncthreads();
    if (threadIdx.x == 0) {
        unsigned* bar = b.bar;
        __builtin_amdgcn_s_waitcnt(0);
        unsigned nloc = b.st[0], nx = b.st[1];
        if (nloc == 0u) { xcd_barrier_complete(bar, b.x, nloc, nx); b.st[0] = nloc; b.st[1] = nx; }
        const unsigned old = xb_add(&bar[XB_XSUB(b.x)], 1u);
        const unsigned gen = old / nloc;
        if (old + 1u == (gen + 1u) * nloc) {
            __builtin_amdgcn_fence(__ATOMIC_RELEASE, "agent");
            asm volatile("s_waitcnt vmcnt(0)" ::: "memory");
            const unsigned og = xb_add(&bar[XB_TOP], 1u);
            const unsigned tg = og / nx;
            if (og + 1u == (tg + 1u) * nx) xb_add(&bar[XB_TOPGEN], 1u);
            else XB_SPIN(xb_ld(&bar[XB_TOPGEN]) == tg, bar);
            __builtin_amdgcn_fence(__ATOMIC_ACQUIRE, "agent");
            xb_add(&bar[XB_XGEN(b.x)], 1u);
            asm volatile("s_waitcnt vmcnt(0)" ::: "memory");
        } else {
            XB_SPIN(xb_ld(&bar[XB_XGEN(b.x)]) == gen, bar);
            __builtin_amdgcn_fence(__ATOMIC_ACQUIRE, "agent");
            asm volatile("s_waitcnt vmcnt(0)" ::: "memory");
        }
    }
    __syncthreads();
}

__device__ __forceinline__ pg8::Seg mkseg(const void* A0, const void* B0, int nM, int nN, int kind, int ksplit = 1) { pg8::Seg s; s.A0 = (const char*)A0; s.B0 = (const char*)B0; s.nM = nM; s.nN = nN; s.kind = kind; s.ksplit = ksplit; return s; }
__device__ __forceinline__ pg8::Sched mksched(int K) { pg8::Sched S; S.s[0] = S.s[1] = S.s[2] = S.s[3] = mkseg(nullptr, nullptr, 0, 0, 0); S.G = gridDim.x; S.c = blockIdx.x; S.tstep = (size_t)256 * K * 2; S.ntk = K / 64; return S; }

__global__ void __launch_bounds__(NTHR) mega_fwd(Params p) {
    extern __shared__ __attribute__((aligned(16))) unsigned char lds_raw[];
    Frame F;
#define REFRAME() do { int t_ = threadIdx.x; asm volatile("" : "+v"(t_)); F.lds = (LAS unsigned char*)lds_raw; F.tid = t_; F.lane = t_ & 63; F.wave = __builtin_amdgcn_readfirstlane(t_ >> 6); \
        F.gw = blockIdx.x * NWAVE + F.wave; F.ngw = gridDim.x * NWAVE; } while (0)
    REFRAME();
    unsigned char* ws = p.ws; unsigned char* dout = (unsigned char*)p.out;
    volatile LAS unsigned* bst = (volatile LAS unsigned*)(F.lds + LDS_BYTES - 16);
    if (F.tid < 4) bst[F.tid] = 0u;
    __syncthreads();
    const XcdBarrier gbar = xcd_barrier_post((unsigned*)(ws + WS_BAR), bst);
#define GSYNC() do { xcd_barrier(gbar); REFRAME(); } while (0)

    ada_phase(F, p);
    wfour_phase(F, p);
    {
        constexpr int I13 = 16 * 176, I2 = 44 * 32, IIN = 16 * (WIN_ROWS / 32), ISQ = 16 * 32;
        Frame F2 = F; const bool extra = gridDim.x == 256 && blockIdx.x >= 144; F2.gw = (blockIdx.x - 144) * NWAVE + F.wave; F2.ngw = 112 * NWAVE;
#define CONV_SPLIT(CALL_A, CALL_B) do { CALL_A; if (gridDim.x != 256) { Frame F2 = F; CALL_B; } else if (extra) { CALL_B; } } while (0)
        { constexpr int A = I13 * 55 / 100; CONV_SPLIT(conv_w13(F, p.w13_a, (bf16*)(ws + WS_W13), 0, A), conv_w13(F2, p.w13_a, (bf16*)(ws + WS_W13), A, I13 - A)); }
        { constexpr int A = I2 * 55 / 100; CONV_SPLIT(conv_plain(F, p.w2_a, FF, D, (bf16*)(ws + WS_W2), 0, A), conv_plain(F2, p.w2_a, FF, D, (bf16*)(ws + WS_W2), A, I2 - A)); }
        { constexpr int A = IIN * 55 / 100; CONV_SPLIT(conv_win(F, p.w_in, (bf16*)(ws + WS_WIN), 0, A), conv_win(F2, p.w_in, (bf16*)(ws + WS_WIN), A, IIN - A)); }
        { constexpr int A = ISQ * 55 / 100; CONV_SPLIT(conv_plain(F, p.w_mproj, D, D, (bf16*)(ws + WS_WMPROJ), 0, A), conv_plain(F2, p.w_mproj, D, D, (bf16*)(ws + WS_WMPROJ), A, ISQ - A));
          CONV_SPLIT(conv_plain(F, p.w_out, D, D, (bf16*)(ws + WS_WOUT), 0, A), conv_plain(F2, p.w_out, D, D, (bf16*)(ws + WS_WOUT), A, ISQ - A)); }
#undef CONV_SPLIT
        { LAS float* scr = (LAS float*)(F.lds + F.wave * 16384);
          for (int it = F.gw; it < 16; it += F.ngw) transpose_item(p.w_in, D, INW, (bf16*)(ws + WS_WG), 0, COL_GATES, 64 * it, scr, F.lane);
          u32x4* z = (u32x4*)(ws + WS_WG + 32 * D * 2); for (int i = blockIdx.x * NTHR + F.tid; i < 224 * D * 2 / 16; i += gridDim.x * NTHR) z[i] = (u32x4){0u, 0u, 0u, 0u}; }
    }
    GSYNC();
    phase_u1(F, p);
    GSYNC();
    { pg8::Sched S = mksched(D); S.s[0] = mkseg(ws + WS_U, ws + WS_W13, MTOK / 256, 22, 0); EpiSwiglu E{(bf16*)(ws + WS_ACT)}; pg8::gemm_phase(F.lds, D, S, E); }
    GSYNC();
    { pg8::Sched S = mksched(FF); S.s[0] = mkseg(ws + WS_ACT, ws + WS_W2, TLAT / 256, 4, 0); S.s[1] = mkseg(ws + WS_ACT + (size_t)TLAT * FF * 2, ws + WS_W2, TCTX / 256, 4, 1, 8);
      EpiDownA E{(bf16*)(ws + WS_Y1), (float*)(ws + WS_Y1C)}; pg8::gemm_phase(F.lds, FF, S, E); }
    GSYNC();
    phase_post_ffn_a(F, p);
    GSYNC();
    { pg8::Sched S = mksched(D); const unsigned char* W = ws + WS_WIN;
      S.s[0] = mkseg(ws + WS_U2, W + (size_t)ROW_Q * D * 2, MTOK / 256, 8, 0);
      S.s[1] = mkseg(W + (size_t)ROW_V * D * 2, ws + WS_U2, 4, MTOK / 256, 2);
      S.s[2] = mkseg(W + (size_t)ROW_F * D * 2, ws + WS_U2, 2, TLAT / 256, 3);
      S.s[3] = mkseg(ws + WS_U2, ws + WS_WG, MTOK / 256, 1, 4);
      EpiProjA E{(bf16*)(ws + WS_QPRE), (bf16*)(ws + WS_KPRE), (bf16*)(ws + WS_VT), (bf16*)(ws + WS_XFT), p.b_in, (float*)(ws + WS_GATES)}; pg8::gemm_phase(F.lds, D, S, E); }
    GSYNC();
    for (int it = blockIdx.x; it < 16 * NCHK; it += gridDim.x) { if (it < 512) m1_item(F, p, it & 15, 2 + (it >> 4)); else m1_item(F, p, (it - 512) & 15, (it - 512) >> 4); }
    GSYNC();
    for (int sid = blockIdx.x; sid < 256; sid += gridDim.x) m2_stream(F, p, sid);
    GSYNC();
    { const bool swp = (blockIdx.x >> 3) & 1;
      if (swp) { for (int it = blockIdx.x; it < 256; it += gridDim.x) fourier_item(F, p, it);
                 constexpr int I13 = 16 * 176, I2 = 44 * 32; conv_w13(F, p.w13_b, (bf16*)(ws + WS_W13B), 0, I13); conv_plain(F, p.w2_b, FF, D, (bf16*)(ws + WS_W2B), 0, I2); __syncthreads(); }
      { pg8::Sched S = mksched(D); S.s[0] = mkseg(ws + WS_U2, ws + WS_WIN + (size_t)ROW_O * D * 2, TLAT / 256, 4, 0);
        EpiX E{(bf16*)(ws + WS_HM), (bf16*)(dout + DO_TF), (const bf16*)(ws + WS_HF), (const bf16*)(ws + WS_HB), p.b_in, p.head_g, (LAS float*)(F.lds + pg8::STAGE_BYTES)}; pg8::gemm_phase(F.lds, D, S, E); }
      if (!swp) { __syncthreads(); for (int it = blockIdx.x; it < 256; it += gridDim.x) fourier_item(F, p, it);
                 constexpr int I13 = 16 * 176, I2 = 44 * 32; conv_w13(F, p.w13_b, (bf16*)(ws + WS_W13B), 0, I13); conv_plain(F, p.w2_b, FF, D, (bf16*)(ws + WS_W2B), 0, I2); } }
    GSYNC();
    if (gridDim.x == 256) {
      pg8::SchedY S; S.base = mksched(D); S.base.s[0] = mkseg(ws + WS_HM, ws + WS_WMPROJ, TLAT / 256, 4, 1); S.base.s[1] = mkseg(ws + WS_UF, ws + WS_WFOUR, TLAT / 256, 4, 2); S.Ag = (const char*)(ws + WS_U2); S.Bg = (const char*)(ws + WS_WIN + (size_t)ROW_GF * D * 2);
      EpiY E{(bf16*)(dout + DO_TF), (bf16*)(ws + WS_TM), p.b_in}; pg8::gemm_phase(F.lds, D, S, E);
    } else {
      { pg8::Sched S = mksched(D); S.s[0] = mkseg(ws + WS_HM, ws + WS_WMPROJ, TLAT / 256, 4, 1); S.s[1] = mkseg(ws + WS_UF, ws + WS_WFOUR, TLAT / 256, 4, 2); EpiY E{(bf16*)(dout + DO_TF), (bf16*)(ws + WS_TM), p.b_in}; pg8::gemm_phase(F.lds, D, S, E); }
      GSYNC();
      { pg8::Sched S = mksched(D); S.s[0] = mkseg(ws + WS_U2, ws + WS_WIN + (size_t)ROW_GF * D * 2, TLAT / 256, 8, 0); EpiY E{(bf16*)(dout + DO_TF), (bf16*)(ws + WS_TM), p.b_in}; pg8::gemm_phase(F.lds, D, S, E); }
    }
    GSYNC();
    { pg8::Sched S = mksched(D); S.s[0] = mkseg(ws + WS_TM, ws + WS_WOUT, TLAT / 256, 4, 0);
      float* xb = (float*)(ws + WS_XCH); unsigned* xc = (unsigned*)(ws + WS_XCNT);
      EpiMix E{p.x, p.norm_g + 3 * D, p.norm_g + 4 * D, (const float*)(ws + WS_MOD), (const bf16*)(dout + DO_D1), (bf16*)(ws + WS_D12), (bf16*)(dout + DO_U3),
               PanelRms{xb, xc}, PanelRms{xb + 65536, xc + 64 * 64}, (LAS float*)(F.lds + pg8::STAGE_BYTES)};
      if (gridDim.x == 256) pg8::gemm_phase(F.lds, D, S, E); }
    GSYNC();
    { pg8::Sched S = mksched(D); S.s[0] = mkseg(dout + DO_U3, ws + WS_W13B, TLAT / 256, 22, 0); EpiSwiglu E{(bf16*)(ws + WS_ACT2)}; pg8::gemm_phase(F.lds, D, S, E); }
    GSYNC();
    { pg8::Sched S = mksched(FF); S.s[0] = mkseg(ws + WS_ACT2, ws + WS_W2B, TLAT / 256, 4, 0);
      EpiFinal E{p.x, p.norm_g + 5 * D, (const float*)(ws + WS_MOD), (const bf16*)(ws + WS_D12), p.out, PanelRms{(float*)(ws + WS_XCH) + 2 * 65536, (unsigned*)(ws + WS_XCNT) + 2 * 64 * 64}, (LAS float*)(F.lds + pg8::STAGE_BYTES)};
      if (gridDim.x == 256) pg8::gemm_phase(F.lds, FF, S, E); }
}

extern "C" void kernel_launch(void* const* d_in, const int* in_sizes, int n_in, void* d_out, int out_size, void* d_ws, size_t ws_size, hipStream_t stream) {
    static int grid = 0;
    if (grid == 0) {
        if (n_in != 19 || out_size != TLAT * D || ws_size < WS_NEED) { fprintf(stderr, "kernel_launch: unexpected problem (n_in %d, out %d, ws %zu)\n", n_in, out_size, ws_size); grid = -1; return; }
        int dev = 0, cus = 0, per_cu = 0;
        if (hipGetDevice(&dev) != hipSuccess || hipDeviceGetAttribute(&cus, hipDeviceAttributeMultiprocessorCount, dev) != hipSuccess) { grid = -1; return; }
        if (hipFuncSetAttribute((const void*)mega_fwd, hipFuncAttributeMaxDynamicSharedMemorySize, LDS_BYTES) != hipSuccess) { fprintf(stderr, "kernel_launch: hipFuncSetAttribute failed\n"); grid = -1; return; }
        if (hipOccupancyMaxActiveBlocksPerMultiprocessor(&per_cu, (const void*)mega_fwd, NTHR, LDS_BYTES) != hipSuccess || per_cu < 1) { fprintf(stderr, "kernel_launch: occupancy query failed (%d)\n", per_cu); (void)hipGetLastError(); grid = -1; return; }
        grid = cus * 1;
        if (grid != 256) fprintf(stderr, "kernel_launch: built for a 256-CU device (fused norm epilogues need one 256x256 unit per workgroup); got %d\n", grid);
        fprintf(stderr, "kernel_launch: %d CUs, %d blocks/CU by the occupancy query, grid %d\n", cus, per_cu, grid);
    }
    if (grid < 0) return;
    Params p{};
    const float** f = (const float**)&p;
    for (int i = 0; i < 19; ++i) f[i] = (const float*)d_in[i];
    p.out = (float*)d_out; p.ws = (unsigned char*)d_ws;
    (void)hipMemsetAsync((char*)d_ws + WS_BAR, 0, 64 * 1024, stream);
    void* args[] = {&p};
    hipError_t e = hipLaunchCooperativeKernel((const void*)mega_fwd, dim3(grid), dim3(NTHR), args, LDS_BYTES, stream);
    if (e != hipSuccess) fprintf(stderr, "kernel_launch: cooperative launch failed: %s (grid %d)\n", hipGetErrorString(e), grid);
}
```

Baseline: 1.169 ms.

## Overlap weight conversion with GEMM phases and fuse post-FFN norm into down-projection

Weight fp32->bf16 conversions move out of the serial prologue and post-Fourier phase. They now run on subsets of workgroups alongside GEMM phases. The first down-projection gains a fused panel-RMS epilogue (EpiMixT), and the K projection gets its own segment in place of the gates GEMM. The EpiX and EpiY epilogues prefetch their loads one step ahead, sigmoid bias terms are precomputed as exp2 factors, and several stores become buffer stores with cache-policy bits. The cost is more complex scheduling and a larger workspace and barrier region, and correctness depends on new layouts such as the HF/HB indexing and fo_map.

```diff
diff --git a/kernel.hip b/kernel.hip
--- a/kernel.hip
+++ b/kernel.hip
@@ -32,6 +32,7 @@
 constexpr size_t WS_WG = 7 * MiB;
 constexpr size_t WS_XCH = 6 * MiB;
 constexpr size_t WS_XCNT = WS_BAR + 16 * 1024;
+constexpr size_t WS_XCH2 = 5 * MiB + 256 * 1024;
 constexpr size_t WS_W13 = 8 * MiB, WS_W2 = 19 * MiB, WS_WIN = 25 * MiB, WS_WFOUR = 38 * MiB, WS_WMPROJ = 40 * MiB, WS_WOUT = 42 * MiB;
 constexpr size_t WS_XFT = 8 * MiB;
 constexpr size_t WS_U = 44 * MiB;
@@ -48,7 +49,7 @@
 constexpr size_t WS_HF = 78 * MiB, WS_HB = 110 * MiB;
 constexpr size_t WS_HM = 174 * MiB;
 constexpr size_t DO_TF = 32 * MiB;
-constexpr size_t WS_W13B = 44 * MiB, WS_W2B = 55 * MiB;
+constexpr size_t WS_W13B = 244 * MiB, WS_W2B = 55 * MiB;
 constexpr size_t WS_TM = 78 * MiB;
 constexpr size_t WS_OUTL = 110 * MiB;
 constexpr size_t WS_D12 = 110 * MiB;
@@ -83,6 +84,8 @@
 __device__ __forceinline__ float rlane(float v, int l) { return __builtin_bit_cast(float, __builtin_amdgcn_readlane(__builtin_bit_cast(int, v), l)); }
 __device__ __forceinline__ float wave_sum(float v) { v = row16_sum(v); return (rlane(v, 0) + rlane(v, 16)) + (rlane(v, 32) + rlane(v, 48)); }
 __device__ __forceinline__ float sigmoidf_(float x) { return __builtin_amdgcn_rcpf(1.0f + __expf(-x)); }
+__device__ __forceinline__ float sigmoid2_(float xs) { return __builtin_amdgcn_rcpf(1.0f + __builtin_amdgcn_exp2f(xs)); }
+__device__ __forceinline__ float sigmoid2b_(float xs, float eb) { return __builtin_amdgcn_rcpf(__builtin_fmaf(__builtin_amdgcn_exp2f(xs), eb, 1.0f)); }
 __device__ __forceinline__ float siluf_(float x) { return x * __builtin_amdgcn_rcpf(1.0f + __expf(-x)); }
 #define LDS_WAIT() asm volatile("s_waitcnt lgkmcnt(0)" ::: "memory")
 #define VM_WAIT() asm volatile("s_waitcnt vmcnt(0)" ::: "memory")
@@ -236,6 +239,11 @@
     *(T*)((char*)base + boff) = v;
 #endif
 }
+template <class T> __device__ __forceinline__ void stgw(void* base, unsigned boff, const T& v) {
+    static_assert(sizeof(T) == 16, "16-byte stores only");
+    const __amdgpu_buffer_rsrc_t rs = __builtin_amdgcn_make_buffer_rsrc(base, (short)0, 0x7fffffff, 0x00020000);
+    __builtin_amdgcn_raw_buffer_store_b128(__builtin_bit_cast(u32x4, v), rs, boff, 0, 16);
+}
 __device__ __forceinline__ u32x4 pack8(const f32x4& v0, const f32x4& v1) { u32x4 w; w.x = cvt_pk_bf16(v0[0], v0[1]); w.y = cvt_pk_bf16(v0[2], v0[3]); w.z = cvt_pk_bf16(v1[0], v1[1]); w.w = cvt_pk_bf16(v1[2], v1[3]); return w; }
 #define ROWGROUPS(ai, m) _Pragma("unroll") for (int ai = 0; ai < 2; ++ai) _Pragma("unroll") for (int m = 0; m < 4; ++m)
 
@@ -248,7 +256,7 @@
             f32x4 h0, h1;
 #pragma unroll
             for (int j = 0; j < 4; ++j) { h0[j] = a0[j] * b0[j] * __builtin_amdgcn_rcpf(1.0f + __builtin_amdgcn_exp2f(-a0[j])); h1[j] = a1[j] * b1[j] * __builtin_amdgcn_rcpf(1.0f + __builtin_amdgcn_exp2f(-a1[j])); }
-            stg(O, off0 + (unsigned)((ai * 128 + m * 16) * FF * 2), pack8(h0, h1));
+            stgw(O, off0 + (unsigned)((ai * 128 + m * 16) * FF * 2), pack8(h0, h1));
         }
     }
 };
@@ -262,21 +270,21 @@
                 const unsigned g0 = (unsigned)(row0 * 16 + 8 * fq) * 4u;
                 ROWGROUPS(ai, m) { stg(G, g0 + (unsigned)((ai * 128 + m * 16) * 64), acc[ai][0][m][0] + b0); stg(G, g0 + (unsigned)((ai * 128 + m * 16) * 64) + 16, acc[ai][0][m][1] + b1); } }
             return; }
-        if (u.kind == 0) {
-            const bool isk = u.pn >= 4; if (!isk && u.pm >= TLAT / 256) return;
-            bf16* O = isk ? Ok : Oq; const int colq = col0 - (isk ? 1024 : 0); const unsigned boff = (unsigned)((isk ? COL_K : COL_Q) + colq) * 4u;
+        if (u.kind == 0 || u.kind == 5) {
+            const bool isk = u.kind == 5;
+            bf16* O = isk ? Ok : Oq; const int colq = col0; const unsigned boff = (unsigned)((isk ? COL_K : COL_Q) + colq) * 4u;
             const unsigned off0 = (unsigned)(row0 * D + colq) * 2u;
 #pragma unroll
             for (int bj = 0; bj < 2; ++bj) {
                 const f32x4 bv0 = ldg<f32x4>(b_in, boff + bj * 512), bv1 = ldg<f32x4>(b_in, boff + bj * 512 + 16);
-                ROWGROUPS(ai, m) stg(O, off0 + (unsigned)((ai * 128 + m * 16) * D * 2) + bj * 256, pack8(acc[ai][bj][m][0] + bv0, acc[ai][bj][m][1] + bv1));
+                ROWGROUPS(ai, m) stgw(O, off0 + (unsigned)((ai * 128 + m * 16) * D * 2) + bj * 256, pack8(acc[ai][bj][m][0] + bv0, acc[ai][bj][m][1] + bv1));
             }
         } else {
             bf16* O = u.kind == 2 ? Ovt : Oxt; const int ldc = u.kind == 2 ? MTOK : TLAT; const unsigned boff = (unsigned)((u.kind == 2 ? COL_V : COL_F) + row0) * 4u;
             const unsigned off0 = (unsigned)(row0 * ldc + col0) * 2u;
             ROWGROUPS(ai, m) { const float bb = ldg<float>(b_in, boff + (unsigned)((ai * 128 + m * 16) * 4)); const unsigned o = off0 + (unsigned)((ai * 128 + m * 16) * ldc * 2);
 #pragma unroll
-                for (int bj = 0; bj < 2; ++bj) stg(O, o + bj * 256, pack8(acc[ai][bj][m][0] + bb, acc[ai][bj][m][1] + bb)); }
+                for (int bj = 0; bj < 2; ++bj) stgw(O, o + bj * 256, pack8(acc[ai][bj][m][0] + bb, acc[ai][bj][m][1] + bb)); }
         }
     }
 };
@@ -284,7 +292,7 @@
     const unsigned off0 = (unsigned)((u.pm * 256 + wr * 64 + fr) * D + u.pn * 256 + wc * 32 + 8 * fq) * 2u;
     ROWGROUPS(ai, m) { const unsigned o = off0 + (unsigned)((ai * 128 + m * 16) * D * 2);
 #pragma unroll
-        for (int bj = 0; bj < 2; ++bj) stg(O, o + bj * 256, pack8(acc[ai][bj][m][0], acc[ai][bj][m][1])); }
+        for (int bj = 0; bj < 2; ++bj) stgw(O, o + bj * 256, pack8(acc[ai][bj][m][0], acc[ai][bj][m][1])); }
 }
 struct EpiBf16 { bf16* O; __device__ __forceinline__ void operator()(ACC_T, const pg8::Unit& u, int wr, int wc, int fr, int fq) const { store_bf16_tile(O, acc, u, wr, wc, fr, fq); } };
 struct EpiDownA { bf16* Y1; float* Y1C;
@@ -298,41 +306,49 @@
 };
 struct EpiX {
     bf16 *HM, *TF; const bf16 *HF, *HB; const float *b_in, *head_g; LAS float* red;
-    __device__ __forceinline__ void operator()(ACC_T, const pg8::Unit& u, int wr, int wc, int fr, int fq) const {
+    __device__ __forceinline__ void operator()(f32x4 (&acc)[2][2][4][2], const pg8::Unit& u, int wr, int wc, int fr, int fq) const {
         if (u.kind == 1) { store_bf16_tile(TF, acc, u, wr, wc, fr, fq); return; }
         const int col0 = u.pn * 256 + wc * 32 + 8 * fq, rt0 = wr * 64 + fr;
         const unsigned off0 = (unsigned)((u.pm * 256 + rt0) * D + col0) * 2u;
-#pragma unroll
-        for (int am = 0; am < 4; ++am) { const int ai = am >> 1, mb = (am & 1) * 2;
-            u32x4 hp[4][2];
-#pragma unroll
-            for (int m = mb; m < mb + 2; ++m) { const unsigned o = off0 + (unsigned)((ai * 128 + m * 16) * D * 2); float s = 0.f;
-#pragma unroll
-                for (int bj = 0; bj < 2; ++bj) { const u32x4 a = ldg<u32x4>(HF, o + bj * 256), b = ldg<u32x4>(HB, o + bj * 256); u32x4 hq;
-#pragma unroll
-                    for (int q = 0; q < 4; ++q) { const float h0 = bflo(a[q]) + bflo(b[q]), h1 = bfhi(a[q]) + bfhi(b[q]); hq[q] = pk2(h0, h1); const float g0 = bflo(hq[q]), g1 = bfhi(hq[q]); s += g0 * g0 + g1 * g1; }
-                    hp[m][bj] = hq; }
-                s += __shfl_xor(s, 16); s += __shfl_xor(s, 32);
-                if (fq == 0) red[(ai * 128 + m * 16 + rt0) * 4 + wc] = s; }
+        const unsigned hoff0 = (unsigned)(((((u.pm * 256) >> 12) * 4 + u.pn) * 8 + wc) * SEQ + ((u.pm * 256) & (SEQ - 1)) + rt0) * 64u + (unsigned)fq * 16u;
+        f32x4 hg[2][2];
+#pragma unroll
+        for (int bj = 0; bj < 2; ++bj) { const unsigned cb = (unsigned)(col0 + bj * 128) * 4u;
+            const f32x4 bo0 = ldg<f32x4>(b_in, COL_O * 4 + cb), bo1 = ldg<f32x4>(b_in, COL_O * 4 + cb + 16); hg[bj][0] = ldg<f32x4>(head_g, cb); hg[bj][1] = ldg<f32x4>(head_g, cb + 16);
+            ROWGROUPS(ai, m) { acc[ai][bj][m][0] += bo0; acc[ai][bj][m][1] += bo1; } }
+        u32x4 la[2], lb[2];
+#define EPIX_LOAD(G) do { _Pragma("unroll") for (int bj = 0; bj < 2; ++bj) { \
+            const unsigned ho = hoff0 + (unsigned)(((((G) >> 2) * 128 + ((G) & 3) * 16) * 64)) + (unsigned)bj * (4u * SEQ * 64u); la[bj] = ldg<u32x4>(HF, ho); lb[bj] = ldg<u32x4>(HB, ho); } } while (0)
+        EPIX_LOAD(0);
+#pragma unroll
+        for (int gi = 0; gi < 8; ++gi) { const int ai = gi >> 2, m = gi & 3;
+            u32x4 hp[2]; float s = 0.f;
+#pragma unroll
+            for (int bj = 0; bj < 2; ++bj) { const u32x4 a = la[bj], b = lb[bj]; u32x4 hq;
+#pragma unroll
+                for (int q = 0; q < 4; ++q) { const float h0 = bflo(a[q]) + bflo(b[q]), h1 = bfhi(a[q]) + bfhi(b[q]); hq[q] = pk2(h0, h1); const float g0 = bflo(hq[q]), g1 = bfhi(hq[q]); s += g0 * g0 + g1 * g1; }
+                hp[bj] = hq; }
+            s += __shfl_xor(s, 16); s += __shfl_xor(s, 32);
+            if (fq == 0) red[(ai * 128 + m * 16 + rt0) * 4 + wc] = s;
+            asm volatile("" ::: "memory");
+            if (gi < 7) EPIX_LOAD(gi + 1);
             LDS_WAIT(); __builtin_amdgcn_s_barrier(); asm volatile("" ::: "memory");
+            const f32x4 ps = *(const LAS f32x4*)(red + (ai * 128 + m * 16 + rt0) * 4);
+            const float rstd = rsqrtf(((ps[0] + ps[1]) + (ps[2] + ps[3])) * (1.0f / 256.0f) + EPS);
 #pragma unroll
             for (int bj = 0; bj < 2; ++bj) {
-                const unsigned cb = (unsigned)(col0 + bj * 128) * 4u;
-                const f32x4 bo0 = ldg<f32x4>(b_in, COL_O * 4 + cb), bo1 = ldg<f32x4>(b_in, COL_O * 4 + cb + 16), hg0 = ldg<f32x4>(head_g, cb), hg1 = ldg<f32x4>(head_g, cb + 16);
-#pragma unroll
-                for (int m = mb; m < mb + 2; ++m) { const f32x4 ps = *(const LAS f32x4*)(red + (ai * 128 + m * 16 + rt0) * 4);
-                    const float rstd = rsqrtf(((ps[0] + ps[1]) + (ps[2] + ps[3])) * (1.0f / 256.0f) + EPS);
-                    const unsigned o = off0 + (unsigned)((ai * 128 + m * 16) * D * 2) + bj * 256;
-                    const u32x4 hq = hp[m][bj];
-                    const f32x4 v0 = acc[ai][bj][m][0] + bo0, v1 = acc[ai][bj][m][1] + bo1;
-                    f32x4 r0, r1;
-                    r0[0] = sigmoidf_(v0[0]) * bflo(hq[0]) * rstd * hg0[0]; r0[1] = sigmoidf_(v0[1]) * bfhi(hq[0]) * rstd * hg0[1];
-                    r0[2] = sigmoidf_(v0[2]) * bflo(hq[1]) * rstd * hg0[2]; r0[3] = sigmoidf_(v0[3]) * bfhi(hq[1]) * rstd * hg0[3];
-                    r1[0] = sigmoidf_(v1[0]) * bflo(hq[2]) * rstd * hg1[0]; r1[1] = sigmoidf_(v1[1]) * bfhi(hq[2]) * rstd * hg1[1];
-                    r1[2] = sigmoidf_(v1[2]) * bflo(hq[3]) * rstd * hg1[2]; r1[3] = sigmoidf_(v1[3]) * bfhi(hq[3]) * rstd * hg1[3];
-                    stg(HM, o, pack8(r0, r1)); } }
+                const unsigned o = off0 + (unsigned)((ai * 128 + m * 16) * D * 2) + bj * 256;
+                const u32x4 hq = hp[bj];
+                const f32x4 v0 = acc[ai][bj][m][0], v1 = acc[ai][bj][m][1]; const f32x4 hg0 = hg[bj][0], hg1 = hg[bj][1];
+                f32x4 r0, r1;
+                r0[0] = sigmoidf_(v0[0]) * bflo(hq[0]) * rstd * hg0[0]; r0[1] = sigmoidf_(v0[1]) * bfhi(hq[0]) * rstd * hg0[1];
+                r0[2] = sigmoidf_(v0[2]) * bflo(hq[1]) * rstd * hg0[2]; r0[3] = sigmoidf_(v0[3]) * bfhi(hq[1]) * rstd * hg0[3];
+                r1[0] = sigmoidf_(v1[0]) * bflo(hq[2]) * rstd * hg1[0]; r1[1] = sigmoidf_(v1[1]) * bfhi(hq[2]) * rstd * hg1[1];
+                r1[2] = sigmoidf_(v1[2]) * bflo(hq[3]) * rstd * hg1[2]; r1[3] = sigmoidf_(v1[3]) * bfhi(hq[3]) * rstd * hg1[3];
+                stg(HM, o, pack8(r0, r1)); }
             asm volatile("" ::: "memory");
         }
+#undef EPIX_LOAD
     }
 };
 struct EpiY {
@@ -342,24 +358,31 @@
         if (u.kind == 2) { store_bf16_tile(TF, acc, u, wr, wc, fr, fq); return; }
         const int ch0 = u.pn * 128 + wc * 32 + 8 * fq;
         const unsigned off0 = (unsigned)((u.pm * 256 + wr * 64 + fr) * D + ch0) * 2u;
-        const f32x4 bf0 = ldg<f32x4>(b_in, (unsigned)(COL_GF + ch0) * 4u), bf1 = ldg<f32x4>(b_in, (unsigned)(COL_GF + ch0) * 4u + 16);
-        const f32x4 bm0 = ldg<f32x4>(b_in, (unsigned)(COL_GM + ch0) * 4u), bm1 = ldg<f32x4>(b_in, (unsigned)(COL_GM + ch0) * 4u + 16);
+        f32x4 bf0 = ldg<f32x4>(b_in, (unsigned)(COL_GF + ch0) * 4u) * -1.4426950408889634f, bf1 = ldg<f32x4>(b_in, (unsigned)(COL_GF + ch0) * 4u + 16) * -1.4426950408889634f;
+        f32x4 bm0 = ldg<f32x4>(b_in, (unsigned)(COL_GM + ch0) * 4u) * -1.4426950408889634f, bm1 = ldg<f32x4>(b_in, (unsigned)(COL_GM + ch0) * 4u + 16) * -1.4426950408889634f;
+#pragma unroll
+        for (int q = 0; q < 4; ++q) { bf0[q] = __builtin_amdgcn_exp2f(bf0[q]); bf1[q] = __builtin_amdgcn_exp2f(bf1[q]); bm0[q] = __builtin_amdgcn_exp2f(bm0[q]); bm1[q] = __builtin_amdgcn_exp2f(bm1[q]); }
+        u32x4 nt[2], nm[2];
+#define EPIY_LOAD(AM) do { _Pragma("unroll") for (int mm = 0; mm < 2; ++mm) { const unsigned o_ = off0 + (unsigned)(((((AM) >> 1) * 128 + ((((AM) & 1) * 2) + mm) * 16) * D * 2)); nt[mm] = ldg<u32x4>(TF, o_); nm[mm] = ldg<u32x4>(TM, o_); } } while (0)
+        EPIY_LOAD(0);
 #pragma unroll
         for (int am = 0; am < 4; ++am) { const int ai = am >> 1, mb = (am & 1) * 2;
-            u32x4 tq[4], tmq[4];
-#pragma unroll
-            for (int m = mb; m < mb + 2; ++m) { const unsigned o = off0 + (unsigned)((ai * 128 + m * 16) * D * 2); tq[m] = ldg<u32x4>(TF, o); tmq[m] = ldg<u32x4>(TM, o); }
-#pragma unroll
-            for (int m = mb; m < mb + 2; ++m) { const unsigned o = off0 + (unsigned)((ai * 128 + m * 16) * D * 2);
-                const u32x4 t = tq[m], tm = tmq[m];
-                const f32x4 f0 = acc[ai][0][m][0] + bf0, f1 = acc[ai][0][m][1] + bf1, g0 = acc[ai][1][m][0] + bm0, g1 = acc[ai][1][m][1] + bm1;
+            u32x4 tq[2], tmq[2];
+#pragma unroll
+            for (int mm = 0; mm < 2; ++mm) { tq[mm] = nt[mm]; tmq[mm] = nm[mm]; }
+            if (am < 3) EPIY_LOAD(am + 1);
+#pragma unroll
+            for (int mm = 0; mm < 2; ++mm) { const int m = mb + mm; const unsigned o = off0 + (unsigned)((ai * 128 + m * 16) * D * 2);
+                const u32x4 t = tq[mm], tm = tmq[mm];
+                const f32x4 f0 = acc[ai][0][m][0], f1 = acc[ai][0][m][1], g0 = acc[ai][1][m][0], g1 = acc[ai][1][m][1];
                 f32x4 r0, r1;
-                r0[0] = sigmoidf_(f0[0]) * bflo(t[0]) + sigmoidf_(g0[0]) * bflo(tm[0]); r0[1] = sigmoidf_(f0[1]) * bfhi(t[0]) + sigmoidf_(g0[1]) * bfhi(tm[0]);
-                r0[2] = sigmoidf_(f0[2]) * bflo(t[1]) + sigmoidf_(g0[2]) * bflo(tm[1]); r0[3] = sigmoidf_(f0[3]) * bfhi(t[1]) + sigmoidf_(g0[3]) * bfhi(tm[1]);
-                r1[0] = sigmoidf_(f1[0]) * bflo(t[2]) + sigmoidf_(g1[0]) * bflo(tm[2]); r1[1] = sigmoidf_(f1[1]) * bfhi(t[2]) + sigmoidf_(g1[1]) * bfhi(tm[2]);
-                r1[2] = sigmoidf_(f1[2]) * bflo(t[3]) + sigmoidf_(g1[2]) * bflo(tm[3]); r1[3] = sigmoidf_(f1[3]) * bfhi(t[3]) + sigmoidf_(g1[3]) * bfhi(tm[3]);
-                stg(TM, o, pack8(r0, r1)); }
+                r0[0] = sigmoid2b_(f0[0], bf0[0]) * bflo(t[0]) + sigmoid2b_(g0[0], bm0[0]) * bflo(tm[0]); r0[1] = sigmoid2b_(f0[1], bf0[1]) * bfhi(t[0]) + sigmoid2b_(g0[1], bm0[1]) * bfhi(tm[0]);
+                r0[2] = sigmoid2b_(f0[2], bf0[2]) * bflo(t[1]) + sigmoid2b_(g0[2], bm0[2]) * bflo(tm[1]); r0[3] = sigmoid2b_(f0[3], bf0[3]) * bfhi(t[1]) + sigmoid2b_(g0[3], bm0[3]) * bfhi(tm[1]);
+                r1[0] = sigmoid2b_(f1[0], bf1[0]) * bflo(t[2]) + sigmoid2b_(g1[0], bm1[0]) * bflo(tm[2]); r1[1] = sigmoid2b_(f1[1], bf1[1]) * bfhi(t[2]) + sigmoid2b_(g1[1], bm1[1]) * bfhi(tm[2]);
+                r1[2] = sigmoid2b_(f1[2], bf1[2]) * bflo(t[3]) + sigmoid2b_(g1[2], bm1[2]) * bflo(tm[3]); r1[3] = sigmoid2b_(f1[3], bf1[3]) * bfhi(t[3]) + sigmoid2b_(g1[3], bm1[3]) * bfhi(tm[3]);
+                stgw(TM, o, pack8(r0, r1)); }
             asm volatile("" ::: "memory"); }
+#undef EPIY_LOAD
     }
 };
 
@@ -391,7 +414,7 @@
     }
 };
 struct EpiFinal {
-    const float *x, *g5, *mod; const bf16* D12; float* out; PanelRms st; LAS float* tab;
+    const float *g5, *mod; const bf16* D12; float* out; PanelRms st; LAS float* tab;
     __device__ __forceinline__ void operator()(ACC_T, const pg8::Unit& u, int wr, int wc, int fr, int fq) const {
         const int wid = wr * 4 + wc, lane = fq * 16 + fr; LAS float* S = tab + 1024;
         st.run(acc, u, wr, wc, fr, fq, tab, S, wid, lane);
@@ -404,17 +427,18 @@
             f32x4 g0 = ldg<f32x4>(g5, cb), g1 = ldg<f32x4>(g5, cb + 16); const f32x4 t0 = ldg<f32x4>(gate, cb), t1 = ldg<f32x4>(gate, cb + 16);
             g0 = g0 * t0 * 0.5f; g1 = g1 * t1 * 0.5f;
             ROWGROUPS(ai, m) { const float rs = S[ai * 128 + m * 16 + rt0]; const unsigned e = e0 + (unsigned)((ai * 128 + m * 16) * D) + bj * 128;
-                const f32x4 x0 = ldg<f32x4>(x, e * 4u), x1 = ldg<f32x4>(x, e * 4u + 16); const u32x4 dd = ldg<u32x4>(D12, e * 2u);
+                const u32x4 dd = ldg<u32x4>(D12, e * 2u);
                 f32x4 o0, o1;
-                o0[0] = x0[0] + bflo(dd[0]); o0[1] = x0[1] + bfhi(dd[0]); o0[2] = x0[2] + bflo(dd[1]); o0[3] = x0[3] + bfhi(dd[1]);
-                o1[0] = x1[0] + bflo(dd[2]); o1[1] = x1[1] + bfhi(dd[2]); o1[2] = x1[2] + bflo(dd[3]); o1[3] = x1[3] + bfhi(dd[3]);
+                o0[0] = bflo(dd[0]); o0[1] = bfhi(dd[0]); o0[2] = bflo(dd[1]); o0[3] = bfhi(dd[1]);
+                o1[0] = bflo(dd[2]); o1[1] = bfhi(dd[2]); o1[2] = bflo(dd[3]); o1[3] = bfhi(dd[3]);
                 o0 = o0 + acc[ai][bj][m][0] * rs * g0; o1 = o1 + acc[ai][bj][m][1] * rs * g1;
                 stg(out, e * 4u, o0); stg(out, e * 4u + 16, o1);
                 asm volatile("" ::: "memory"); } }
     }
 };
-struct EpiMix {
-    const float *x, *g3, *g4, *mod; const bf16* D1; bf16 *D12, *U3; PanelRms st1, st2; LAS float* tab;
+template <bool XRES, int ig, int isc, int ish>
+struct EpiMixT {
+    const void* res; const float *ga, *gb, *mod; bf16 *Hout, *Uout; PanelRms st1, st2; LAS float* tab;
     __device__ __forceinline__ void operator()(f32x4 (&acc)[2][2][4][2], const pg8::Unit& u, int wr, int wc, int fr, int fq) const {
         const int wid = wr * 4 + wc, lane = fq * 16 + fr; LAS float* S = tab + 1024;
         st1.run(acc, u, wr, wc, fr, fq, tab, S, wid, lane);
@@ -424,59 +448,77 @@
 #pragma unroll
         for (int bj = 0; bj < 2; ++bj) {
             const unsigned cb = (unsigned)(col0 + bj * 128) * 4u;
-            f32x4 g0 = ldg<f32x4>(g3, cb), g1 = ldg<f32x4>(g3, cb + 16); const f32x4 t0 = ldg<f32x4>(mv + 5 * 1024, cb), t1 = ldg<f32x4>(mv + 5 * 1024, cb + 16);
-            g0 = g0 * t0; g1 = g1 * t1;
+            f32x4 g0 = ldg<f32x4>(ga, cb), g1 = ldg<f32x4>(ga, cb + 16); const f32x4 t0 = ldg<f32x4>(mv + ig * 1024, cb), t1 = ldg<f32x4>(mv + ig * 1024, cb + 16);
+            g0 = g0 * t0 * (XRES ? 0.5f : 1.0f); g1 = g1 * t1 * (XRES ? 0.5f : 1.0f);
             ROWGROUPS(ai, m) { const float rs = S[ai * 128 + m * 16 + rt0]; const unsigned e = e0 + (unsigned)((ai * 128 + m * 16) * D) + bj * 128;
-                const u32x4 dd = ldg<u32x4>(D1, e * 2u);
                 f32x4 d0, d1;
-                d0[0] = bflo(dd[0]); d0[1] = bfhi(dd[0]); d0[2] = bflo(dd[1]); d0[3] = bfhi(dd[1]); d1[0] = bflo(dd[2]); d1[1] = bfhi(dd[2]); d1[2] = bflo(dd[3]); d1[3] = bfhi(dd[3]);
+                if constexpr (XRES) { d0 = ldg<f32x4>(res, e * 4u); d1 = ldg<f32x4>(res, e * 4u + 16); }
+                else { const u32x4 dd = ldg<u32x4>(res, e * 2u);
+                    d0[0] = bflo(dd[0]); d0[1] = bfhi(dd[0]); d0[2] = bflo(dd[1]); d0[3] = bfhi(dd[1]); d1[0] = bflo(dd[2]); d1[1] = bfhi(dd[2]); d1[2] = bflo(dd[3]); d1[3] = bfhi(dd[3]); }
                 d0 = d0 + acc[ai][bj][m][0] * rs * g0; d1 = d1 + acc[ai][bj][m][1] * rs * g1;
-                const u32x4 pk = pack8(d0, d1); stg(D12, e * 2u, pk);
-                const f32x4 x0 = ldg<f32x4>(x, e * 4u), x1 = ldg<f32x4>(x, e * 4u + 16);
+                const u32x4 pk = pack8(d0, d1); stg(Hout, e * 2u, pk);
                 f32x4 h0, h1;
-                h0[0] = x0[0] + bflo(pk[0]); h0[1] = x0[1] + bfhi(pk[0]); h0[2] = x0[2] + bflo(pk[1]); h0[3] = x0[3] + bfhi(pk[1]);
-                h1[0] = x1[0] + bflo(pk[2]); h1[1] = x1[1] + bfhi(pk[2]); h1[2] = x1[2] + bflo(pk[3]); h1[3] = x1[3] + bfhi(pk[3]);
+                h0[0] = bflo(pk[0]); h0[1] = bfhi(pk[0]); h0[2] = bflo(pk[1]); h0[3] = bfhi(pk[1]);
+                h1[0] = bflo(pk[2]); h1[1] = bfhi(pk[2]); h1[2] = bflo(pk[3]); h1[3] = bfhi(pk[3]);
                 acc[ai][bj][m][0] = h0; acc[ai][bj][m][1] = h1;
                 asm volatile("" ::: "memory"); } }
         st2.run(acc, u, wr, wc, fr, fq, tab, S, wid, lane);
 #pragma unroll
         for (int bj = 0; bj < 2; ++bj) {
             const unsigned cb = (unsigned)(col0 + bj * 128) * 4u;
-            f32x4 g0 = ldg<f32x4>(g4, cb), g1 = ldg<f32x4>(g4, cb + 16); const f32x4 c0 = ldg<f32x4>(mv + 7 * 1024, cb), c1 = ldg<f32x4>(mv + 7 * 1024, cb + 16);
-            const f32x4 s0 = ldg<f32x4>(mv + 6 * 1024, cb), s1 = ldg<f32x4>(mv + 6 * 1024, cb + 16);
+            f32x4 g0 = ldg<f32x4>(gb, cb), g1 = ldg<f32x4>(gb, cb + 16); const f32x4 c0 = ldg<f32x4>(mv + isc * 1024, cb), c1 = ldg<f32x4>(mv + isc * 1024, cb + 16);
+            const f32x4 s0 = ldg<f32x4>(mv + ish * 1024, cb), s1 = ldg<f32x4>(mv + ish * 1024, cb + 16);
             g0 = g0 * (c0 + 1.0f); g1 = g1 * (c1 + 1.0f);
             ROWGROUPS(ai, m) { const float rs = S[ai * 128 + m * 16 + rt0]; const unsigned e = e0 + (unsigned)((ai * 128 + m * 16) * D) + bj * 128;
-                stg(U3, e * 2u, pack8(acc[ai][bj][m][0] * rs * g0 + s0, acc[ai][bj][m][1] * rs * g1 + s1)); } }
+                stg(Uout, e * 2u, pack8(acc[ai][bj][m][0] * rs * g0 + s0, acc[ai][bj][m][1] * rs * g1 + s1)); } }
     }
 };
 
 struct Frame { LAS unsigned char* lds; int tid, lane, wave, gw, ngw; };
 
-__device__ __forceinline__ void transpose_item(const float* W, int K, int Nsrc, bf16* WT, int dst_row0, int src_col0, int k0, LAS float* scr, int lane, float scale = 1.0f) {
-    float tv[32];
-    { const float* wp = W + (size_t)(k0 + (lane >> 5)) * Nsrc + src_col0 + (lane & 31);
-#pragma unroll
-      for (int i = 0; i < 32; ++i) tv[i] = __builtin_nontemporal_load(wp + (size_t)(2 * i) * Nsrc); }
+struct TrItem { const float* src; int Nsrc, dst_row0, k0; float scale; };
+__device__ __forceinline__ void tr_load(float (&tv)[32], const TrItem& t, int lane) {
+    const float* wp = t.src + (size_t)(lane >> 5) * t.Nsrc + (lane & 31);
+#pragma unroll
+    for (int i = 0; i < 32; ++i) tv[i] = __builtin_nontemporal_load(wp + (size_t)(2 * i) * t.Nsrc);
+}
+__device__ __forceinline__ void tr_to_lds(const float (&tv)[32], float scale, LAS float* scr, int lane) {
 #pragma unroll
     for (int i = 0; i < 32; ++i) scr[(2 * i + (lane >> 5)) * 33 + (lane & 31)] = tv[i] * scale;
+}
+__device__ __forceinline__ void tr_store(const TrItem& t, int K, bf16* WT, LAS float* scr, int lane) {
     LDS_WAIT(); asm volatile("" ::: "memory");
     const int c = lane & 7;
 #pragma unroll
     for (int j = 0; j < 4; ++j) { const int n = (lane >> 3) + 8 * j; const LAS float* s = scr + (8 * c) * 33 + n;
         u32x4 o; o.x = pk2(s[0 * 33], s[1 * 33]); o.y = pk2(s[2 * 33], s[3 * 33]); o.z = pk2(s[4 * 33], s[5 * 33]); o.w = pk2(s[6 * 33], s[7 * 33]);
-        *(u32x4*)(WT + (size_t)(dst_row0 + n) * K + k0 + 8 * c) = o; }
+        *(u32x4*)(WT + (size_t)(t.dst_row0 + n) * K + t.k0 + 8 * c) = o; }
     LDS_WAIT(); asm volatile("" ::: "memory");
 }
+__device__ __forceinline__ void transpose_item(const float* W, int K, int Nsrc, bf16* WT, int dst_row0, int src_col0, int k0, LAS float* scr, int lane, float scale = 1.0f) {
+    float tv[32]; const TrItem t{W + (size_t)k0 * Nsrc + src_col0, Nsrc, dst_row0, k0, scale};
+    tr_load(tv, t, lane); tr_to_lds(tv, scale, scr, lane); tr_store(t, K, WT, scr, lane);
+}
+template <class Mk>
+__device__ __forceinline__ void conv_loop(const Frame& F, int it0, int its, int K, bf16* dst, const Mk& mk) {
+    LAS float* scr = (LAS float*)(F.lds + F.wave * 16384);
+    float tv[32]; int it = it0 + F.gw; const int end = it0 + its;
+    TrItem cur = mk(it < end ? it : it0);
+    if (it < end) tr_load(tv, cur, F.lane);
+    while (it < end) { const int ni = it + F.ngw;
+        tr_to_lds(tv, cur.scale, scr, F.lane);
+        const TrItem nxt = mk(ni < end ? ni : it0);
+        if (ni < end) tr_load(tv, nxt, F.lane);
+        tr_store(cur, K, dst, scr, F.lane);
+        cur = nxt; it = ni; }
+}
 __device__ __forceinline__ void conv_w13(const Frame& F, const float* w13, bf16* dst, int it0, int its) {
-    LAS float* scr = (LAS float*)(F.lds + F.wave * 16384);
-    for (int it = it0 + F.gw; it < it0 + its; it += F.ngw) { const int r = it, kb = r / 176, nb = r % 176, n0 = 32 * nb, j = n0 >> 8, s = (n0 >> 7) & 1, i0 = n0 & 127;
-        transpose_item(w13, D, 2 * FF, dst, n0, s * FF + 128 * j + i0, 64 * kb, scr, F.lane, s ? 0.6931471805599453f : 1.4426950408889634f); }
+    conv_loop(F, it0, its, D, dst, [&](int r) { const int kb = r / 176, nb = r % 176, n0 = 32 * nb, j = n0 >> 8, s = (n0 >> 7) & 1, i0 = n0 & 127;
+        return TrItem{w13 + (size_t)(64 * kb) * (2 * FF) + s * FF + 128 * j + i0, 2 * FF, n0, 64 * kb, s ? 0.6931471805599453f : 1.4426950408889634f}; });
 }
 __device__ __forceinline__ void conv_plain(const Frame& F, const float* W, int K, int N, bf16* dst, int it0, int its) {
-    LAS float* scr = (LAS float*)(F.lds + F.wave * 16384);
     const int nblk = N / 32;
-    for (int it = it0 + F.gw; it < it0 + its; it += F.ngw) { const int r = it, kb = r / nblk, nb = r % nblk;
-        transpose_item(W, K, N, dst, 32 * nb, 32 * nb, 64 * kb, scr, F.lane); }
+    conv_loop(F, it0, its, K, dst, [&](int r) { const int kb = r / nblk, nb = r % nblk; return TrItem{W + (size_t)(64 * kb) * N + 32 * nb, N, 32 * nb, 64 * kb, 1.0f}; });
 }
 __device__ __forceinline__ int win_src_col(int n0) {
     if (n0 < ROW_K) return COL_Q + n0;
@@ -487,10 +529,8 @@
     { const int r = n0 - ROW_GF, j = r >> 8, sg = (r >> 7) & 1, i0 = r & 127; return (sg ? COL_GM : COL_GF) + 128 * j + i0; }
 }
 __device__ __forceinline__ void conv_win(const Frame& F, const float* w_in, bf16* dst, int it0, int its) {
-    LAS float* scr = (LAS float*)(F.lds + F.wave * 16384);
     constexpr int nblk = WIN_ROWS / 32;
-    for (int it = it0 + F.gw; it < it0 + its; it += F.ngw) { const int r = it, kb = r / nblk, nb = r % nblk;
-        transpose_item(w_in, D, INW, dst, 32 * nb, win_src_col(32 * nb), 64 * kb, scr, F.lane); }
+    conv_loop(F, it0, its, D, dst, [&](int r) { const int kb = r / nblk, nb = r % nblk; return TrItem{w_in + (size_t)(64 * kb) * INW + win_src_col(32 * nb), INW, 32 * nb, 64 * kb, (32 * nb >= ROW_GF) ? -1.4426950408889634f : 1.0f}; });
 }
 
 __device__ __forceinline__ void ada_phase(const Frame& F, const Params& p) {
@@ -514,25 +554,28 @@
         __syncthreads();
     }
 }
-__device__ __forceinline__ void wfour_phase(const Frame& F, const Params& p) {
-    LAS float* ct = (LAS float*)(F.lds + 32768);
+__device__ __forceinline__ void wfour_phase(const Frame& F, const Params& p, int gw, int ngw) {
+    LAS float* ct = (LAS float*)(F.lds + 131072);
     if (F.tid < 128) ct[F.tid] = cosf((float)F.tid * (6.283185307179586f / 128.0f));
     __syncthreads();
     bf16* WF = (bf16*)(p.ws + WS_WFOUR);
-    for (int task = blockIdx.x * NTHR + F.tid; task < 1024 * 128; task += gridDim.x * NTHR) {
-        const int n = task & 1023, jg = task >> 10, i = jg >> 1, pq = jg & 1, f0 = 8 * i, g = f0 >> 7, ch0 = f0 & 127;
-        float a[8];
-#pragma unroll
-        for (int t = 0; t < 8; ++t) a[t] = 0.f;
-        const float* wp = p.w_four + (size_t)(g * 128) * 1024 + n;
-        const int sh = pq ? 96 : 0;
-#pragma unroll 8
-        for (int k3 = 0; k3 < 128; ++k3) { const float w = wp[(size_t)k3 * 1024];
-#pragma unroll
-            for (int t = 0; t < 8; ++t) a[t] += ct[(k3 * (ch0 + t) + sh) & 127] * w; }
-        const float scl = pq ? -0.08838834764831845f : 0.08838834764831845f;
-        u32x4 o; o.x = pk2(a[0] * scl, a[1] * scl); o.y = pk2(a[2] * scl, a[3] * scl); o.z = pk2(a[4] * scl, a[5] * scl); o.w = pk2(a[6] * scl, a[7] * scl);
-        *(u32x4*)(WF + (size_t)n * 1024 + 8 * jg) = o;
+    const int l15 = F.lane & 15, l4 = F.lane >> 4;
+    for (int task = gw; task < 1024; task += ngw) {
+        const int g = task >> 8, nt = (task >> 2) & 63, jq = task & 3;
+        float b[32];
+        { const float* wp = p.w_four + (size_t)(g * 128 + l4) * 1024 + 16 * nt + l15;
+#pragma unroll
+          for (int kk = 0; kk < 32; ++kk) b[kk] = wp[(size_t)(4 * kk) * 1024]; }
+#pragma unroll
+        for (int jt = 0; jt < 4; ++jt) {
+            const int jj = 64 * jq + 16 * jt + l15, pq = (jj >> 3) & 1, ch = 8 * (jj >> 4) + (jj & 7), sh = pq ? 96 : 0;
+            const float scl = pq ? -0.08838834764831845f : 0.08838834764831845f;
+            f32x4 acc = {0.f, 0.f, 0.f, 0.f};
+#pragma unroll
+            for (int kk = 0; kk < 32; ++kk) { const float av = scl * ct[((4 * kk + l4) * ch + sh) & 127]; acc = __builtin_amdgcn_mfma_f32_16x16x4f32(av, b[kk], acc, 0, 0, 0); }
+            u32x2 o; o.x = pk2(acc[0], acc[1]); o.y = pk2(acc[2], acc[3]);
+            *(u32x2*)(WF + (size_t)(16 * nt + l15) * 1024 + 256 * g + 64 * jq + 16 * jt + 4 * l4) = o;
+        }
     }
     __syncthreads();
 }
@@ -547,6 +590,10 @@
 __device__ __forceinline__ void st_row_bf16(bf16* r, int lane, const Row& a) { u32x2* q = (u32x2*)r + lane;
 #pragma unroll
     for (int j = 0; j < 4; ++j) { u32x2 w; w.x = pk2(a.v[j][0], a.v[j][1]); w.y = pk2(a.v[j][2], a.v[j][3]); q[64 * j] = w; } }
+__device__ __forceinline__ void st_row_bf16_wt(bf16* r, int lane, const Row& a) {
+    const __amdgpu_buffer_rsrc_t rs = __builtin_amdgcn_make_buffer_rsrc((void*)r, (short)0, 0x7fffffff, 0x00020000);
+#pragma unroll
+    for (int j = 0; j < 4; ++j) { u32x2 w; w.x = pk2(a.v[j][0], a.v[j][1]); w.y = pk2(a.v[j][2], a.v[j][3]); __builtin_amdgcn_raw_buffer_store_b64(w, rs, (unsigned)(lane * 8 + j * 512), 0, 16); } }
 __device__ __forceinline__ void st_row_f32(float* r, int lane, const Row& a) { f32x4* q = (f32x4*)r + lane;
 #pragma unroll
     for (int j = 0; j < 4; ++j) q[64 * j] = a.v[j]; }
@@ -594,26 +641,50 @@
 __device__ __forceinline__ int lat_row(const Frame& F, int k) { const int rl = (F.gw >> 2) + k * (F.ngw >> 2); return rl < SEQ ? (F.gw & 3) * SEQ + rl : -1; }
 __device__ __forceinline__ void phase_u1(const Frame& F, const Params& p) {
     bf16* U = (bf16*)(p.ws + WS_U);
-    { const int v = F.gw & 3; const Row gs = rmul1p(ld_row_f32(p.norm_g, F.lane), ld_row_f32(modp(p, v, 1), F.lane)), sh = ld_row_f32(modp(p, v, 0), F.lane);
-      for (int k0 = 0; lat_row(F, k0) >= 0; k0 += 4) { Row xr[4]; int rr[4];
-#pragma unroll
-          for (int q = 0; q < 4; ++q) { rr[q] = lat_row(F, k0 + q); if (rr[q] >= 0) xr[q] = ld_row_f32(p.x + (size_t)rr[q] * D, F.lane); }
-#pragma unroll
-          for (int q = 0; q < 4; ++q) if (rr[q] >= 0) st_row_bf16(U + (size_t)rr[q] * D, F.lane, modnorm2(xr[q], gs, sh)); } }
+    const int v = F.gw & 3, rc0 = F.gw;
+    Row xc; if (rc0 < TCTX) xc = ld_row_f32(p.ctx + (size_t)rc0 * D, F.lane);
+    for (int k0 = 0; lat_row(F, k0) >= 0; k0 += 8) { Row xr[8]; int rr[8];
+#pragma unroll
+        for (int q = 0; q < 8; ++q) { rr[q] = lat_row(F, k0 + q); if (rr[q] >= 0) xr[q] = ld_row_f32(p.x + (size_t)rr[q] * D, F.lane); }
+        const Row gs = rmul1p(ld_row_f32(p.norm_g, F.lane), ld_row_f32(modp(p, v, 1), F.lane)), sh = ld_row_f32(modp(p, v, 0), F.lane);
+#pragma unroll
+        for (int q = 0; q < 8; ++q) if (rr[q] >= 0) st_row_bf16_wt(U + (size_t)rr[q] * D, F.lane, modnorm2(xr[q], gs, sh)); }
     { const Row gs = rmul1p(ld_row_f32(p.norm_g, F.lane), ld_row_f32(modp(p, 4, 1), F.lane)), sh = ld_row_f32(modp(p, 4, 0), F.lane);
-      for (int rc = F.gw; rc < TCTX; rc += F.ngw) st_row_bf16(U + (size_t)(TLAT + rc) * D, F.lane, modnorm2(ld_row_f32(p.ctx + (size_t)rc * D, F.lane), gs, sh)); }
+      if (rc0 < TCTX) st_row_bf16_wt(U + (size_t)(TLAT + rc0) * D, F.lane, modnorm2(xc, gs, sh));
+      for (int rc = rc0 + F.ngw; rc < TCTX; rc += F.ngw) st_row_bf16_wt(U + (size_t)(TLAT + rc) * D, F.lane, modnorm2(ld_row_f32(p.ctx + (size_t)rc * D, F.lane), gs, sh)); }
+}
+__device__ __forceinline__ void gate_stage(const Frame& F, const Params& p, LAS bf16x8* wg) {
+    const bf16* WG = (const bf16*)(p.ws + WS_WG);
+    for (int i = F.tid; i < 2048; i += NTHR) { const int s_ = i >> 6, l = i & 63; wg[i] = ((const bf16x8*)(WG + (size_t)(l & 15) * D))[4 * s_ + (l >> 4)]; }
+}
+__device__ __forceinline__ void gate_tile(const Frame& F, const Params& p, const LAS bf16x8* wg, int row0) {
+    const bf16* U = (const bf16*)(p.ws + WS_U2); float* G = (float*)(p.ws + WS_GATES);
+    const int l = F.lane, fr = l & 15, fq = l >> 4;
+    LAS unsigned char* scr = F.lds + 32768 + F.wave * 4352;
+    const u32x4* gp = (const u32x4*)(U + (size_t)row0 * D) + (size_t)fq * 128 + fr;
+    u32x4 a[8][4];
+#pragma unroll
+    for (int e8 = 0; e8 < 8; ++e8)
+#pragma unroll
+        for (int rg = 0; rg < 4; ++rg) a[e8][rg] = gp[(4 * rg) * 128 + 16 * e8];
+    f32x4 acc = {0.f, 0.f, 0.f, 0.f};
+#pragma unroll
+    for (int e8 = 0; e8 < 8; ++e8) {
+#pragma unroll
+        for (int rg = 0; rg < 4; ++rg) *(LAS u32x4*)(scr + ((4 * rg + fq) * 17 + fr) * 16) = a[e8][rg];
+        asm volatile("s_waitcnt lgkmcnt(0)" ::: "memory");
+#pragma unroll
+        for (int s4 = 0; s4 < 4; ++s4) { const bf16x8 av = *(const LAS bf16x8*)(scr + (fr * 17 + 4 * s4 + fq) * 16); acc = __builtin_amdgcn_mfma_f32_16x16x32_bf16(av, wg[(4 * e8 + s4) * 64 + l], acc, 0, 0, 0); }
+        asm volatile("s_waitcnt lgkmcnt(0)" ::: "memory");
+    }
+    const float bias = p.b_in[COL_GATES + fr];
+#pragma unroll
+    for (int r = 0; r < 4; ++r) G[(size_t)(row0 + 4 * fq + r) * 16 + fr] = acc[r] + bias;
 }
 __device__ __forceinline__ void phase_post_ffn_a(const Frame& F, const Params& p) {
-    bf16* U = (bf16*)(p.ws + WS_U2); bf16* D1 = (bf16*)((unsigned char*)p.out + DO_D1); const bf16* Y1 = (const bf16*)(p.ws + WS_Y1);
-    { const int v = F.gw & 3; const Row gg = rscale(rmul(ld_row_f32(p.norm_g + 1 * D, F.lane), ld_row_f32(modp(p, v, 2), F.lane)), 0.5f);
-      const Row gs = rmul1p(ld_row_f32(p.norm_g + 2 * D, F.lane), ld_row_f32(modp(p, v, 4), F.lane)), sh = ld_row_f32(modp(p, v, 3), F.lane);
-      for (int k0 = 0; lat_row(F, k0) >= 0; k0 += 4) { Row xr[4], yr[4]; int rr[4];
-#pragma unroll
-          for (int q = 0; q < 4; ++q) { rr[q] = lat_row(F, k0 + q); if (rr[q] >= 0) { yr[q] = ld_row_bf16(Y1 + (size_t)rr[q] * D, F.lane); xr[q] = ld_row_f32(p.x + (size_t)rr[q] * D, F.lane); } }
-#pragma unroll
-          for (int q = 0; q < 4; ++q) if (rr[q] >= 0) { const Row dl = round_bf16(gated_norm2(yr[q], gg)); st_row_bf16(D1 + (size_t)rr[q] * D, F.lane, dl);
-              st_row_bf16(U + (size_t)rr[q] * D, F.lane, modnorm2(radd(xr[q], dl), gs, sh)); } } }
-    { const Row gg = rscale(rmul(ld_row_f32(p.norm_g + 1 * D, F.lane), ld_row_f32(modp(p, 4, 2), F.lane)), 0.5f);
+    bf16* U = (bf16*)(p.ws + WS_U2);
+    if (F.gw < TCTX) {
+      const Row gg = rscale(rmul(ld_row_f32(p.norm_g + 1 * D, F.lane), ld_row_f32(modp(p, 4, 2), F.lane)), 0.5f);
       const Row gs = rmul1p(ld_row_f32(p.norm_g + 2 * D, F.lane), ld_row_f32(modp(p, 4, 4), F.lane)), sh = ld_row_f32(modp(p, 4, 3), F.lane);
       for (int rc = F.gw; rc < TCTX; rc += F.ngw) { const float* yc = (const float*)(p.ws + WS_Y1C) + (size_t)rc * D;
           Row y = radd(radd(ld_row_f32(yc, F.lane), ld_row_f32(yc + (size_t)TCTX * D, F.lane)), radd(ld_row_f32(yc + (size_t)2 * TCTX * D, F.lane), ld_row_f32(yc + (size_t)3 * TCTX * D, F.lane)));
@@ -801,7 +872,7 @@
     const bf16x8* KT = (const bf16x8*)(p.ws + WS_KT) + (size_t)bh * NCHK * 4096 + wa * 1024 + lane;
     const bf16x8* Q = (const bf16x8*)(p.ws + WS_Q) + (size_t)bh * 32 * 4096 + wa * 1024 + lane;
     const bf16x8* P = (const bf16x8*)((const unsigned char*)p.out + DO_P) + (size_t)(dir * 16 + bh) * 32 * 2048 + wa * 512 + lane;
-    bf16* H = (bf16*)(p.ws + (dir ? WS_HB : WS_HF)) + (size_t)(b * SEQ) * D + h * 256 + slice * 32;
+    bf16* H = (bf16*)(p.ws + (dir ? WS_HB : WS_HF)) + (size_t)((bh * 8 + slice) * SEQ) * 32;
     for (int i = tid; i < M2_TAB / 4; i += NTHR) ((LAS unsigned*)L)[i] = 0u;
     if (tid < 2 * NCHK) scs[tid] = CS[tid];
     __syncthreads();
@@ -838,12 +909,13 @@
 #pragma unroll
           for (int u = 0; u < 2; ++u) { const int j = jj + u;
             const M2Step sj = m2_step(dir, b, j), sn = m2_step(dir, b, j + 1);
-            M2_LDQ(qa[u ^ 1], sn);
+            const bf16x8* qn_ = Q + (size_t)(sn.is_lat ? sn.cp - 2 : 0) * 4096;
+            if (!sj.is_lat) { M2_LDQ(qa[u ^ 1], sn); }
             if (j > 0) { const M2Step sp = m2_step(dir, b, j - 1);
                 if (sp.is_lat) {
 #pragma unroll
                     for (int i2 = 0; i2 < 2; ++i2) { const int pc = tr + 256 * i2; const u32x4 hv = *(const LAS u32x4*)(L + M2_HS + ((j - 1) & 1) * 8192 + pc * 16);
-                        *(u32x4*)(H + (size_t)(sp.tl0 + (pc >> 2)) * D + (pc & 3) * 8) = hv; } } }
+                        stgw(H, (unsigned)(sp.tl0 * 64 + pc * 16), hv); } } }
             if (sj.is_lat) {
                 const LAS unsigned char* sCT = L + M2_CT + (j & 1) * M2_CTB; const LAS unsigned char* sVT = L + M2_VT + (j & 1) * M2_VTB;
                 const LAS float* tb = (const LAS float*)(L + M2_TAB + (j % 3) * M2_TABB);
@@ -865,6 +937,8 @@
                     for (int nt = 0; nt < 3; ++nt) {
                         aI[0][nt] = __builtin_amdgcn_mfma_f32_16x16x32_bf16(qa[u][0][k], bc[nt], aI[0][nt], 0, 0, 0);
                         aI[1][nt] = __builtin_amdgcn_mfma_f32_16x16x32_bf16(qa[u][1][k], bc[nt], aI[1][nt], 0, 0, 0); }
+                    qa[u ^ 1][0][k] = qn_[k * 64]; qa[u ^ 1][1][k] = qn_[(8 + k) * 64];
+                    __builtin_amdgcn_sched_barrier(0);
 #pragma unroll
                     for (int nt = 0; nt < 3; ++nt) bc[nt] = bn[nt]; }
                 { bf16x8 vc[2], vn2[2];
@@ -899,7 +973,7 @@
           if (sp.is_lat) {
 #pragma unroll
             for (int i2 = 0; i2 < 2; ++i2) { const int pc = tr + 256 * i2; const u32x4 hv = *(const LAS u32x4*)(L + M2_HS + ((NCHK - 1) & 1) * 8192 + pc * 16);
-                *(u32x4*)(H + (size_t)(sp.tl0 + (pc >> 2)) * D + (pc & 3) * 8) = hv; } } }
+                stgw(H, (unsigned)(sp.tl0 * 64 + pc * 16), hv); } } }
     } else {
         bf16x8 ka[2][4][4];
         f32x4 accC[4][3];
@@ -915,7 +989,9 @@
 #pragma unroll
           for (int u = 0; u < 2; ++u) { const int j = jj + u;
             const M2Step sn = m2_step(dir, b, j + 1), sn2 = m2_step(dir, b, j + 2);
-            M2_LDK(ka[u ^ 1], sn);
+            M2_VSTAGE(j + 1, vna, vnb);
+            M2_TABLES(j + 2, sn2, tn2);
+            const bf16x8* kn_ = KT + (size_t)sn.cp * 4096;
             const LAS unsigned char* sVW = L + M2_VW + (j & 1) * M2_VWB; const float dec = sdec[j];
             const u32x4 vxa = *(const u32x4*)(VT + sn2.tokrow0), vxb = *(const u32x4*)(VT + (size_t)16 * MTOK + sn2.tokrow0);
             const f32x4 tn3 = *(const f32x4*)(TS + (size_t)(m2_step(dir, b, j + 3).p0 + (tr & 127)) * 4);
@@ -936,6 +1012,9 @@
 #pragma unroll
                     for (int mt = 0; mt < 4; ++mt) accC[mt][nt] = __builtin_amdgcn_mfma_f32_16x16x32_bf16(ka[u][mt][k], wc[nt], accC[mt][nt], 0, 0, 0);
 #pragma unroll
+                for (int mt = 0; mt < 4; ++mt) ka[u ^ 1][mt][k] = kn_[(mt * 4 + k) * 64];
+                __builtin_amdgcn_sched_barrier(0);
+#pragma unroll
                 for (int nt = 0; nt < 3; ++nt) wc[nt] = wn[nt]; } }
             { LAS unsigned char* dCT = L + M2_CT + ((j + 1) & 1) * M2_CTB;
 #pragma unroll
@@ -943,8 +1022,6 @@
 #pragma unroll
                 for (int nt = 0; nt < 3; ++nt) { u32x2 o; o.x = pk2(accC[mt][nt][0], accC[mt][nt][1]); o.y = pk2(accC[mt][nt][2], accC[mt][nt][3]);
                     *(LAS u32x2*)(dCT + (16 * nt + fr) * 544 + (64 * wa + 16 * mt + 4 * fq) * 2) = o; } }
-            M2_VSTAGE(j + 1, vna, vnb);
-            M2_TABLES(j + 2, sn2, tn2);
             vna = vxa; vnb = vxb; tn2 = tn3;
             __syncthreads();
           }
@@ -1021,6 +1098,7 @@
 __device__ __forceinline__ pg8::Seg mkseg(const void* A0, const void* B0, int nM, int nN, int kind, int ksplit = 1) { pg8::Seg s; s.A0 = (const char*)A0; s.B0 = (const char*)B0; s.nM = nM; s.nN = nN; s.kind = kind; s.ksplit = ksplit; return s; }
 __device__ __forceinline__ pg8::Sched mksched(int K) { pg8::Sched S; S.s[0] = S.s[1] = S.s[2] = S.s[3] = mkseg(nullptr, nullptr, 0, 0, 0); S.G = gridDim.x; S.c = blockIdx.x; S.tstep = (size_t)256 * K * 2; S.ntk = K / 64; return S; }
 
+__device__ __forceinline__ int fo_map(int c) { const int x = c & 7, slot = c >> 3, j = slot & 3, G = (slot >> 2) * 8 + x; return G * 4 + j; }
 __global__ void __launch_bounds__(NTHR) mega_fwd(Params p) {
     extern __shared__ __attribute__((aligned(16))) unsigned char lds_raw[];
     Frame F;
@@ -1034,50 +1112,56 @@
     const XcdBarrier gbar = xcd_barrier_post((unsigned*)(ws + WS_BAR), bst);
 #define GSYNC() do { xcd_barrier(gbar); REFRAME(); } while (0)
 
+#define SUBF(first, count) Frame F2 = F; const bool mine = gridDim.x != 256 || (int)blockIdx.x >= (first); if (gridDim.x == 256) { F2.gw = ((int)blockIdx.x - (first)) * NWAVE + F.wave; F2.ngw = (count) * NWAVE; }
+    constexpr int I13 = 16 * 176, I2 = 44 * 32, IIN = 16 * (WIN_ROWS / 32), ISQ = 16 * 32;
     ada_phase(F, p);
-    wfour_phase(F, p);
-    {
-        constexpr int I13 = 16 * 176, I2 = 44 * 32, IIN = 16 * (WIN_ROWS / 32), ISQ = 16 * 32;
-        Frame F2 = F; const bool extra = gridDim.x == 256 && blockIdx.x >= 144; F2.gw = (blockIdx.x - 144) * NWAVE + F.wave; F2.ngw = 112 * NWAVE;
-#define CONV_SPLIT(CALL_A, CALL_B) do { CALL_A; if (gridDim.x != 256) { Frame F2 = F; CALL_B; } else if (extra) { CALL_B; } } while (0)
-        { constexpr int A = I13 * 55 / 100; CONV_SPLIT(conv_w13(F, p.w13_a, (bf16*)(ws + WS_W13), 0, A), conv_w13(F2, p.w13_a, (bf16*)(ws + WS_W13), A, I13 - A)); }
-        { constexpr int A = I2 * 55 / 100; CONV_SPLIT(conv_plain(F, p.w2_a, FF, D, (bf16*)(ws + WS_W2), 0, A), conv_plain(F2, p.w2_a, FF, D, (bf16*)(ws + WS_W2), A, I2 - A)); }
-        { constexpr int A = IIN * 55 / 100; CONV_SPLIT(conv_win(F, p.w_in, (bf16*)(ws + WS_WIN), 0, A), conv_win(F2, p.w_in, (bf16*)(ws + WS_WIN), A, IIN - A)); }
-        { constexpr int A = ISQ * 55 / 100; CONV_SPLIT(conv_plain(F, p.w_mproj, D, D, (bf16*)(ws + WS_WMPROJ), 0, A), conv_plain(F2, p.w_mproj, D, D, (bf16*)(ws + WS_WMPROJ), A, ISQ - A));
-          CONV_SPLIT(conv_plain(F, p.w_out, D, D, (bf16*)(ws + WS_WOUT), 0, A), conv_plain(F2, p.w_out, D, D, (bf16*)(ws + WS_WOUT), A, ISQ - A)); }
-#undef CONV_SPLIT
-        { LAS float* scr = (LAS float*)(F.lds + F.wave * 16384);
-          for (int it = F.gw; it < 16; it += F.ngw) transpose_item(p.w_in, D, INW, (bf16*)(ws + WS_WG), 0, COL_GATES, 64 * it, scr, F.lane);
-          u32x4* z = (u32x4*)(ws + WS_WG + 32 * D * 2); for (int i = blockIdx.x * NTHR + F.tid; i < 224 * D * 2 / 16; i += gridDim.x * NTHR) z[i] = (u32x4){0u, 0u, 0u, 0u}; }
-    }
+    { SUBF(144, 112);
+      if (mine) { conv_w13(F2, p.w13_a, (bf16*)(ws + WS_W13), 0, I13);
+        LAS float* scr = (LAS float*)(F.lds + F.wave * 16384);
+        for (int it = F2.gw; it < 16; it += F2.ngw) transpose_item(p.w_in, D, INW, (bf16*)(ws + WS_WG), 0, COL_GATES, 64 * it, scr, F.lane);
+        u32x4* z = (u32x4*)(ws + WS_WG + 32 * D * 2); for (int i = (F2.gw >> 3) * NTHR + F.tid; i < 224 * D * 2 / 16; i += (F2.ngw >> 3) * NTHR) z[i] = (u32x4){0u, 0u, 0u, 0u}; } }
     GSYNC();
     phase_u1(F, p);
     GSYNC();
     { pg8::Sched S = mksched(D); S.s[0] = mkseg(ws + WS_U, ws + WS_W13, MTOK / 256, 22, 0); EpiSwiglu E{(bf16*)(ws + WS_ACT)}; pg8::gemm_phase(F.lds, D, S, E); }
+    { SUBF(216, 40); if (mine) { __syncthreads(); conv_plain(F2, p.w2_a, FF, D, (bf16*)(ws + WS_W2), 0, I2); } }
     GSYNC();
-    { pg8::Sched S = mksched(FF); S.s[0] = mkseg(ws + WS_ACT, ws + WS_W2, TLAT / 256, 4, 0); S.s[1] = mkseg(ws + WS_ACT + (size_t)TLAT * FF * 2, ws + WS_W2, TCTX / 256, 4, 1, 8);
+    { pg8::Sched S = mksched(FF); S.s[0] = mkseg(ws + WS_ACT, ws + WS_W2, TLAT / 256, 4, 0);
+      float* xb = (float*)(ws + WS_XCH2); unsigned* xc = (unsigned*)(ws + WS_XCNT) + 3 * 64 * 64;
+      EpiMixT<true, 2, 4, 3> E{p.x, p.norm_g + 1 * D, p.norm_g + 2 * D, (const float*)(ws + WS_MOD), (bf16*)(dout + DO_D1), (bf16*)(ws + WS_U2),
+                      PanelRms{xb, xc}, PanelRms{xb + 65536, xc + 64 * 64}, (LAS float*)(F.lds + pg8::STAGE_BYTES)};
+      if (gridDim.x == 256) pg8::gemm_phase(F.lds, FF, S, E); }
+    { pg8::Sched S = mksched(FF); S.s[0] = mkseg(ws + WS_ACT + (size_t)TLAT * FF * 2, ws + WS_W2, TCTX / 256, 4, 1, 8);
       EpiDownA E{(bf16*)(ws + WS_Y1), (float*)(ws + WS_Y1C)}; pg8::gemm_phase(F.lds, FF, S, E); }
+    { SUBF(128, 128); if (mine) { __syncthreads(); conv_win(F2, p.w_in, (bf16*)(ws + WS_WIN), 0, IIN); } }
     GSYNC();
     phase_post_ffn_a(F, p);
     GSYNC();
     { pg8::Sched S = mksched(D); const unsigned char* W = ws + WS_WIN;
-      S.s[0] = mkseg(ws + WS_U2, W + (size_t)ROW_Q * D * 2, MTOK / 256, 8, 0);
-      S.s[1] = mkseg(W + (size_t)ROW_V * D * 2, ws + WS_U2, 4, MTOK / 256, 2);
-      S.s[2] = mkseg(W + (size_t)ROW_F * D * 2, ws + WS_U2, 2, TLAT / 256, 3);
-      S.s[3] = mkseg(ws + WS_U2, ws + WS_WG, MTOK / 256, 1, 4);
+      S.s[0] = mkseg(ws + WS_U2, W + (size_t)ROW_Q * D * 2, TLAT / 256, 4, 0);
+      S.s[1] = mkseg(ws + WS_U2, W + (size_t)ROW_K * D * 2, MTOK / 256, 4, 5);
+      S.s[2] = mkseg(W + (size_t)ROW_V * D * 2, ws + WS_U2, 4, MTOK / 256, 2);
+      S.s[3] = mkseg(W + (size_t)ROW_F * D * 2, ws + WS_U2, 2, TLAT / 256, 3);
       EpiProjA E{(bf16*)(ws + WS_QPRE), (bf16*)(ws + WS_KPRE), (bf16*)(ws + WS_VT), (bf16*)(ws + WS_XFT), p.b_in, (float*)(ws + WS_GATES)}; pg8::gemm_phase(F.lds, D, S, E); }
+    { SUBF(160, 96); if (mine) { __syncthreads(); { const float* w13 = p.w13_b; const float* wmp = p.w_mproj; const float* wou = p.w_out;
+          conv_loop(F2, 0, I13 + 2 * ISQ, D, (bf16*)ws, [&](int r) {
+            if (r < I13) { const int kb = r / 176, nb = r % 176, n0 = 32 * nb, j = n0 >> 8, s_ = (n0 >> 7) & 1, i0 = n0 & 127;
+                return TrItem{w13 + (size_t)(64 * kb) * (2 * FF) + s_ * FF + 128 * j + i0, 2 * FF, (int)(WS_W13B / (D * 2)) + n0, 64 * kb, s_ ? 0.6931471805599453f : 1.4426950408889634f}; }
+            const int q = r - I13, sel = q >= ISQ, r2 = sel ? q - ISQ : q, kb = r2 / 32, nb = r2 % 32;
+            return TrItem{(sel ? wou : wmp) + (size_t)(64 * kb) * D + 32 * nb, D, (int)((sel ? WS_WOUT : WS_WMPROJ) / (D * 2)) + 32 * nb, 64 * kb, 1.0f}; }); }
+        __syncthreads(); gate_stage(F, p, (LAS bf16x8*)F.lds); __syncthreads();
+        for (int t = F2.gw; t < MTOK / 16; t += F2.ngw) gate_tile(F, p, (const LAS bf16x8*)F.lds, 16 * t); } }
     GSYNC();
     for (int it = blockIdx.x; it < 16 * NCHK; it += gridDim.x) { if (it < 512) m1_item(F, p, it & 15, 2 + (it >> 4)); else m1_item(F, p, (it - 512) & 15, (it - 512) >> 4); }
+    { SUBF(32, 224); if (mine) { __syncthreads(); wfour_phase(F, p, F2.gw, F2.ngw); } }
     GSYNC();
     for (int sid = blockIdx.x; sid < 256; sid += gridDim.x) m2_stream(F, p, sid);
     GSYNC();
-    { const bool swp = (blockIdx.x >> 3) & 1;
-      if (swp) { for (int it = blockIdx.x; it < 256; it += gridDim.x) fourier_item(F, p, it);
-                 constexpr int I13 = 16 * 176, I2 = 44 * 32; conv_w13(F, p.w13_b, (bf16*)(ws + WS_W13B), 0, I13); conv_plain(F, p.w2_b, FF, D, (bf16*)(ws + WS_W2B), 0, I2); __syncthreads(); }
+    { const bool swp = (blockIdx.x >> 5) & 1;
+      if (swp) { for (int it = blockIdx.x; it < 256; it += gridDim.x) fourier_item(F, p, fo_map(it)); __syncthreads(); }
       { pg8::Sched S = mksched(D); S.s[0] = mkseg(ws + WS_U2, ws + WS_WIN + (size_t)ROW_O * D * 2, TLAT / 256, 4, 0);
         EpiX E{(bf16*)(ws + WS_HM), (bf16*)(dout + DO_TF), (const bf16*)(ws + WS_HF), (const bf16*)(ws + WS_HB), p.b_in, p.head_g, (LAS float*)(F.lds + pg8::STAGE_BYTES)}; pg8::gemm_phase(F.lds, D, S, E); }
-      if (!swp) { __syncthreads(); for (int it = blockIdx.x; it < 256; it += gridDim.x) fourier_item(F, p, it);
-                 constexpr int I13 = 16 * 176, I2 = 44 * 32; conv_w13(F, p.w13_b, (bf16*)(ws + WS_W13B), 0, I13); conv_plain(F, p.w2_b, FF, D, (bf16*)(ws + WS_W2B), 0, I2); } }
+      if (!swp) { __syncthreads(); for (int it = blockIdx.x; it < 256; it += gridDim.x) fourier_item(F, p, fo_map(it)); } }
     GSYNC();
     if (gridDim.x == 256) {
       pg8::SchedY S; S.base = mksched(D); S.base.s[0] = mkseg(ws + WS_HM, ws + WS_WMPROJ, TLAT / 256, 4, 1); S.base.s[1] = mkseg(ws + WS_UF, ws + WS_WFOUR, TLAT / 256, 4, 2); S.Ag = (const char*)(ws + WS_U2); S.Bg = (const char*)(ws + WS_WIN + (size_t)ROW_GF * D * 2);
@@ -1090,14 +1174,15 @@
     GSYNC();
     { pg8::Sched S = mksched(D); S.s[0] = mkseg(ws + WS_TM, ws + WS_WOUT, TLAT / 256, 4, 0);
       float* xb = (float*)(ws + WS_XCH); unsigned* xc = (unsigned*)(ws + WS_XCNT);
-      EpiMix E{p.x, p.norm_g + 3 * D, p.norm_g + 4 * D, (const float*)(ws + WS_MOD), (const bf16*)(dout + DO_D1), (bf16*)(ws + WS_D12), (bf16*)(dout + DO_U3),
+      EpiMixT<false, 5, 7, 6> E{dout + DO_D1, p.norm_g + 3 * D, p.norm_g + 4 * D, (const float*)(ws + WS_MOD), (bf16*)(ws + WS_D12), (bf16*)(dout + DO_U3),
                PanelRms{xb, xc}, PanelRms{xb + 65536, xc + 64 * 64}, (LAS float*)(F.lds + pg8::STAGE_BYTES)};
       if (gridDim.x == 256) pg8::gemm_phase(F.lds, D, S, E); }
     GSYNC();
     { pg8::Sched S = mksched(D); S.s[0] = mkseg(dout + DO_U3, ws + WS_W13B, TLAT / 256, 22, 0); EpiSwiglu E{(bf16*)(ws + WS_ACT2)}; pg8::gemm_phase(F.lds, D, S, E); }
+    { SUBF(128, 128); if (mine) { __syncthreads(); conv_plain(F2, p.w2_b, FF, D, (bf16*)(ws + WS_W2B), 0, I2); } }
     GSYNC();
     { pg8::Sched S = mksched(FF); S.s[0] = mkseg(ws + WS_ACT2, ws + WS_W2B, TLAT / 256, 4, 0);
-      EpiFinal E{p.x, p.norm_g + 5 * D, (const float*)(ws + WS_MOD), (const bf16*)(ws + WS_D12), p.out, PanelRms{(float*)(ws + WS_XCH) + 2 * 65536, (unsigned*)(ws + WS_XCNT) + 2 * 64 * 64}, (LAS float*)(F.lds + pg8::STAGE_BYTES)};
+      EpiFinal E{p.norm_g + 5 * D, (const float*)(ws + WS_MOD), (const bf16*)(ws + WS_D12), p.out, PanelRms{(float*)(ws + WS_XCH) + 2 * 65536, (unsigned*)(ws + WS_XCNT) + 2 * 64 * 64}, (LAS float*)(F.lds + pg8::STAGE_BYTES)};
       if (gridDim.x == 256) pg8::gemm_phase(F.lds, FF, S, E); }
 }
 
@@ -1118,7 +1203,7 @@
     const float** f = (const float**)&p;
     for (int i = 0; i < 19; ++i) f[i] = (const float*)d_in[i];
     p.out = (float*)d_out; p.ws = (unsigned char*)d_ws;
-    (void)hipMemsetAsync((char*)d_ws + WS_BAR, 0, 64 * 1024, stream);
+    (void)hipMemsetAsync((char*)d_ws + WS_BAR, 0, 128 * 1024, stream);
     void* args[] = {&p};
     hipError_t e = hipLaunchCooperativeKernel((const void*)mega_fwd, dim3(grid), dim3(NTHR), args, LDS_BYTES, stream);
     if (e != hipSuccess) fprintf(stderr, "kernel_launch: cooperative launch failed: %s (grid %d)\n", hipGetErrorString(e), grid);
```

Result: faster. 1.105 ms, median of 3 (-5.4%).
